# Performance work log

Measured on AMD Instinct MI355X. Metric: run time of the kernel, lower is better.

## Reference

```python
"""Two-layer interleaved hybrid trunk for a chunk-streaming encoder.

Layer i uses token mixer (i mod 2): 0 -> HGRN2 gated linear recurrence with state
expansion (chunkwise form), 1 -> FoX forgetting attention (softmax attention with a
cumulative log-forget-gate bias, swept in 128-query blocks). Each layer is
    x <- x + W_out( mixer(RMSNorm(x)) * silu(gate) )
where the layer's single combined input projection produces all mixer streams plus
the SiLU gate path (Mamba-style widened branch, no separate channel mixer).
A final RMSNorm is applied to the residual stream.

Inputs:
  x          (BATCH, SEQ, D_MODEL)
  norm_w     (DEPTH, D_MODEL)                pre-norm gains
  w_in_a     (N_A, D_MODEL, 4*D_INNER)       HGRN2 [q | f | i | gate]
  lb_logits  (N_A+1, HGRN_KEY)               forget lower-bound logits (shared across HGRN2 layers)
  o_norm_a   (N_A, D_INNER)                  HGRN2 per-head output RMSNorm gains
  w_out_a    (N_A, D_INNER, D_MODEL)
  w_in_b     (N_B, D_MODEL, 4*D_INNER+N_HEADS) FoX [q | k | v | gate | forget logits]
  b_f        (N_B, N_HEADS)                  FoX forget-gate biases
  w_out_b    (N_B, D_INNER, D_MODEL)
  final_norm (D_MODEL,)
Output: (BATCH, SEQ, D_MODEL)
"""
import math
import jax, jax.numpy as jnp
from jax import lax

D_MODEL = 4096
BATCH = 2
SEQ = 4096
DEPTH = 2

CHUNK = 64
N_MIXERS = 2
EXPAND = 2
D_INNER = EXPAND * D_MODEL
HEAD_DIM = 128
N_HEADS = D_INNER // HEAD_DIM
HGRN_EXPAND = 128
HGRN_KEY = N_HEADS * HGRN_EXPAND
HGRN_BLOCK = CHUNK // 4
Q_BLOCK = 2 * CHUNK
N_A = (DEPTH + 1) // 2
N_B = DEPTH // 2
EPS = 1e-6


def rms_norm(x, w):
    xf = x.astype(jnp.float32)
    y = xf * lax.rsqrt(jnp.mean(xf * xf, axis=-1, keepdims=True) + EPS)
    return (y * w.astype(jnp.float32)).astype(x.dtype)


def hgrn2_chunkwise(q, k, v, log_f):
    """S_t = diag(f_t) S_{t-1} + k_t outer v_t ; o_t = S_t^T q_t, computed blockwise.
    q, k, log_f: (B,S,H,DK) float32; v: (B,S,H,DV) float32 -> (B,S,H,DV)."""
    B, S, H, DK = q.shape
    DV = v.shape[-1]
    L = HGRN_BLOCK
    N = S // L

    def to_blocks(t):
        return t.reshape(B, N, L, H, t.shape[-1]).transpose(1, 0, 3, 2, 4)

    qb, kb, vb, gb = (to_blocks(t) for t in (q, k, v, log_f))
    mask = jnp.tril(jnp.ones((L, L), dtype=bool))

    def step(state, xs):
        qc, kc, vc, gc = xs
        G = jnp.cumsum(gc, axis=-2)
        q_dec = qc * jnp.exp(G)
        k_inv = kc * jnp.exp(-G)
        scores = jnp.where(mask, jnp.einsum('bhtd,bhsd->bhts', q_dec, k_inv), 0.0)
        o = (jnp.einsum('bhts,bhsv->bhtv', scores, vc)
             + jnp.einsum('bhtd,bhdv->bhtv', q_dec, state))
        G_last = G[:, :, -1:, :]
        k_end = kc * jnp.exp(G_last - G)
        state = (jnp.exp(G_last[:, :, 0, :])[..., None] * state
                 + jnp.einsum('bhsd,bhsv->bhdv', k_end, vc))
        return state, o

    state0 = jnp.zeros((B, H, DK, DV), jnp.float32)
    _, o = lax.scan(step, state0, (qb, kb, vb, gb))
    return o.transpose(1, 0, 3, 2, 4).reshape(B, S, H, DV)


def hgrn2_mixer(h, w_in, o_norm, lb):
    """h: (B,S,D) -> gated branch output (B,S,D_INNER). lb: (HGRN_KEY,) lower bound."""
    B, S, _ = h.shape
    proj = jnp.einsum('bsd,de->bse', h, w_in)
    q, f, i, gate = jnp.split(proj, 4, axis=-1)
    forget = lb + (1.0 - lb) * jax.nn.sigmoid(f.astype(jnp.float32))
    k = 1.0 - forget
    log_f = jnp.log(forget)
    qh = jax.nn.silu(q.astype(jnp.float32)).reshape(B, S, N_HEADS, HGRN_EXPAND)
    kh = k.reshape(B, S, N_HEADS, HGRN_EXPAND)
    gh = log_f.reshape(B, S, N_HEADS, HGRN_EXPAND)
    vh = i.astype(jnp.float32).reshape(B, S, N_HEADS, HEAD_DIM)
    o = hgrn2_chunkwise(qh, kh, vh, gh)
    o = o * lax.rsqrt(jnp.mean(o * o, axis=-1, keepdims=True) + EPS)
    o = o.reshape(B, S, D_INNER) * o_norm.astype(jnp.float32)
    return (o * jax.nn.silu(gate.astype(jnp.float32))).astype(h.dtype)


def fox_mixer(h, w_in, b_f):
    """Forgetting attention: logit[t,s] = q_t.k_s/sqrt(d) + c_t - c_s, s <= t,
    c = cumsum(log sigmoid(w_f.x + b_f)). h: (B,S,D) -> (B,S,D_INNER)."""
    B, S, _ = h.shape
    proj = jnp.einsum('bsd,de->bse', h, w_in)
    q, k, v, gate = jnp.split(proj[..., :4 * D_INNER], 4, axis=-1)
    f_logit = proj[..., 4 * D_INNER:].astype(jnp.float32) + b_f.astype(jnp.float32)
    c = jnp.cumsum(jax.nn.log_sigmoid(f_logit), axis=1).transpose(0, 2, 1)
    qh = q.reshape(B, S, N_HEADS, HEAD_DIM)
    kh = k.reshape(B, S, N_HEADS, HEAD_DIM)
    vh = v.reshape(B, S, N_HEADS, HEAD_DIM)
    scale = 1.0 / math.sqrt(HEAD_DIM)
    outs = []
    for start in range(0, S, Q_BLOCK):
        end = start + Q_BLOCK
        logits = jnp.einsum('bqhd,bkhd->bhqk', qh[:, start:end], kh[:, :end]).astype(jnp.float32) * scale
        logits = logits + c[:, :, start:end, None] - c[:, :, None, :end]
        q_pos = start + jnp.arange(Q_BLOCK)[:, None]
        k_pos = jnp.arange(end)[None, :]
        logits = jnp.where(q_pos >= k_pos, logits, -jnp.inf)
        p = jax.nn.softmax(logits, axis=-1)
        outs.append(jnp.einsum('bhqk,bkhd->bqhd', p.astype(vh.dtype), vh[:, :end]))
    o = jnp.concatenate(outs, axis=1).reshape(B, S, D_INNER)
    return (o.astype(jnp.float32) * jax.nn.silu(gate.astype(jnp.float32))).astype(h.dtype)


def setup_inputs(seed: int = 0) -> dict:
    key = jax.random.key(seed)
    ks = jax.random.split(key, 12)
    f32 = jnp.float32
    x = jax.random.normal(ks[0], (BATCH, SEQ, D_MODEL), f32)
    norm_w = 1.0 + 0.02 * jax.random.normal(ks[1], (DEPTH, D_MODEL), f32)
    w_in_a = jax.random.normal(ks[2], (N_A, D_MODEL, 4 * D_INNER), f32) * D_MODEL ** -0.5
    lb_logits = 0.5 * jax.random.normal(ks[3], (N_A + 1, HGRN_KEY), f32)
    o_norm_a = 1.0 + 0.02 * jax.random.normal(ks[4], (N_A, D_INNER), f32)
    w_out_a = jax.random.normal(ks[5], (N_A, D_INNER, D_MODEL), f32) * D_INNER ** -0.5
    w_in_b = jax.random.normal(ks[6], (N_B, D_MODEL, 4 * D_INNER + N_HEADS), f32) * D_MODEL ** -0.5
    b_f = jax.random.uniform(ks[7], (N_B, N_HEADS), f32, 1.0, 4.0)
    w_out_b = jax.random.normal(ks[8], (N_B, D_INNER, D_MODEL), f32) * D_INNER ** -0.5
    final_norm = 1.0 + 0.02 * jax.random.normal(ks[9], (D_MODEL,), f32)
    return {"x": x, "norm_w": norm_w, "w_in_a": w_in_a, "lb_logits": lb_logits,
            "o_norm_a": o_norm_a, "w_out_a": w_out_a, "w_in_b": w_in_b, "b_f": b_f,
            "w_out_b": w_out_b, "final_norm": final_norm}


def reference(x, norm_w, w_in_a, lb_logits, o_norm_a, w_out_a, w_in_b, b_f, w_out_b, final_norm):
    lower_bounds = jnp.cumsum(jax.nn.softmax(lb_logits.astype(jnp.float32), axis=0), axis=0)
    for i in range(DEPTH):
        h = rms_norm(x, norm_w[i])
        j = i // N_MIXERS
        if i % N_MIXERS == 0:
            y = hgrn2_mixer(h, w_in_a[j], o_norm_a[j], lower_bounds[j])
            x = x + jnp.einsum('bse,ed->bsd', y, w_out_a[j])
        else:
            y = fox_mixer(h, w_in_b[j], b_f[j])
            x = x + jnp.einsum('bse,ed->bsd', y, w_out_b[j])
    return rms_norm(x, final_norm)
```

## Files before the change

### kernel.hip

```cpp
#include <hip/hip_runtime.h>
#include <cstdio>
#include <cstdint>

constexpr int NB = 2, SEQ = 4096, D = 4096, DI = 8192, NH = 64, HD = 128;
constexpr int M = NB * SEQ;
constexpr int LDP = 4 * DI;
constexpr int NWB = 4 * DI + NH;
constexpr float EPS = 1e-6f;
namespace pg8 {
#define PG8_LAS __attribute__((address_space(3)))
typedef unsigned short bf16_t;
typedef short bf16x8 __attribute__((ext_vector_type(8)));
typedef float f32x4 __attribute__((ext_vector_type(4)));
typedef unsigned u32x4 __attribute__((ext_vector_type(4)));
constexpr int BM = 256, BK = 64, HALF = 128, HTB = HALF * BK * 2  , STAGE_BYTES = 8 * HTB, NXCD = 8, WGM = 8;

__host__ __device__ __forceinline__ int lds_byte(int r, int c) { const int st = (r >> 4) * 2 + (c >> 5), rr = r & 15, cc = c & 31, ob = rr * 64 + cc * 2; return st * 1024 + (ob ^ (((ob >> 9) & 1) << 5)); }
__host__ __device__ __forceinline__ void stage_rc(int b, int& R, int& C) { const int st = b / 1024, sb = b % 1024, swz = sb ^ (((sb >> 9) & 1) << 5); R = (st >> 1) * 16 + swz / 64; C = (st & 1) * 32 + (swz % 64) / 2; }
__host__ __device__ __forceinline__ int perm32(int rho) { const int n = rho >> 4, i = rho & 15; return 8 * (i >> 2) + 4 * n + (i & 3); }

struct Unit { int pm, pn; };
struct Gemm { const bf16_t* A; const bf16_t* Bt; int M, N, K, pad; };

struct StaticOrder {
    int nM, nN, nwg, G, c;
    __host__ __device__ void init(int M, int N, int G_, int c_) { nM = M / BM; nN = N / BM; nwg = nM * nN; G = G_; c = c_; }
    __host__ __device__ bool next(int i, Unit& u) const {
        const long L = (long)i * G + c; if (L >= nwg) return false;
        int wgid = (int)L; { const int q = nwg / NXCD, r = nwg % NXCD, xcd = wgid % NXCD, off = wgid / NXCD; wgid = (xcd < r ? xcd * (q + 1) : r * (q + 1) + (xcd - r) * q) + off; }
        const int nig = WGM * nN, gid = wgid / nig, fm = gid * WGM, gsz = (nM - fm) < WGM ? (nM - fm) : WGM;
        u.pm = fm + ((wgid % nig) % gsz); u.pn = (wgid % nig) / gsz; return true;
    }
    __device__ __forceinline__ void a_ready(const Unit&) const {}
    __device__ __forceinline__ void done(const Unit&) const {}
};

__device__ __forceinline__ unsigned cvt_pk_bf16(float lo, float hi) { unsigned r; asm volatile("v_cvt_pk_bf16_f32 %0, %1, %2" : "=v"(r) : "v"(lo), "v"(hi)); return r; }
__device__ __forceinline__ float silu_f(float x) { return x * __builtin_amdgcn_rcpf(1.0f + __builtin_amdgcn_exp2f(-1.4426950408889634f * x)); }

template <int LAYER> struct EpiAct {
    static constexpr bool PERM = true, AFTER_DRAIN = false;
    bf16_t* O; const float* lbl; int ldc, pad;
    __device__ __forceinline__ void operator()(const f32x4 (&acc)[2][2][4][2], const Unit& u, int wr, int wc, int fr, int fq) const {
        const int sec = u.pn >> 5;
        const int row0 = u.pm * BM + wr * 64 + fr, col0 = u.pn * BM + wc * 32 + 8 * fq;
        const int mode = (LAYER == 0) ? ((sec == 0 || sec == 3) ? 1 : (sec == 1 ? 2 : 0)) : (sec == 3 ? 1 : 0);
        if (mode == 2) {
            float lb[2][8], om[2][8];
#pragma unroll
            for (int bj = 0; bj < 2; ++bj) { const int c = col0 + bj * HALF - 8192;
                const f32x4 a0 = *(const f32x4*)(lbl + c), a1 = *(const f32x4*)(lbl + c + 4), b0 = *(const f32x4*)(lbl + 8192 + c), b1 = *(const f32x4*)(lbl + 8192 + c + 4);
#pragma unroll
                for (int e = 0; e < 4; ++e) { const float x0 = __builtin_amdgcn_rcpf(1.0f + __builtin_amdgcn_exp2f(1.4426950408889634f * (b0[e] - a0[e]))), x1 = __builtin_amdgcn_rcpf(1.0f + __builtin_amdgcn_exp2f(1.4426950408889634f * (b1[e] - a1[e])));
                    lb[bj][e] = x0; om[bj][e] = 1.0f - x0; lb[bj][4 + e] = x1; om[bj][4 + e] = 1.0f - x1; } }
#pragma unroll
            for (int ai = 0; ai < 2; ++ai)
#pragma unroll
                for (int m = 0; m < 4; ++m) { bf16_t* rowp = O + (size_t)(row0 + ai * HALF + m * 16) * ldc + col0;
#pragma unroll
                    for (int bj = 0; bj < 2; ++bj) { float v[8];
#pragma unroll
                        for (int e = 0; e < 8; ++e) { const float f = acc[ai][bj][m][e >> 2][e & 3];
                            const float sg = __builtin_amdgcn_rcpf(1.0f + __builtin_amdgcn_exp2f(-1.4426950408889634f * f));
                            v[e] = 0.6931471805599453f * __builtin_amdgcn_logf(lb[bj][e] + om[bj][e] * sg); }
                        u32x4 w; w.x = cvt_pk_bf16(v[0], v[1]); w.y = cvt_pk_bf16(v[2], v[3]); w.z = cvt_pk_bf16(v[4], v[5]); w.w = cvt_pk_bf16(v[6], v[7]);
                        *(u32x4*)(rowp + bj * HALF) = w; } }
        } else if (mode == 1) {
#pragma unroll
            for (int ai = 0; ai < 2; ++ai)
#pragma unroll
                for (int m = 0; m < 4; ++m) { bf16_t* rowp = O + (size_t)(row0 + ai * HALF + m * 16) * ldc + col0;
#pragma unroll
                    for (int bj = 0; bj < 2; ++bj) { float v[8];
#pragma unroll
                        for (int e = 0; e < 8; ++e) v[e] = silu_f(acc[ai][bj][m][e >> 2][e & 3]);
                        u32x4 w; w.x = cvt_pk_bf16(v[0], v[1]); w.y = cvt_pk_bf16(v[2], v[3]); w.z = cvt_pk_bf16(v[4], v[5]); w.w = cvt_pk_bf16(v[6], v[7]);
                        *(u32x4*)(rowp + bj * HALF) = w; } }
        } else {
#pragma unroll
            for (int ai = 0; ai < 2; ++ai)
#pragma unroll
                for (int m = 0; m < 4; ++m) { bf16_t* rowp = O + (size_t)(row0 + ai * HALF + m * 16) * ldc + col0;
#pragma unroll
                    for (int bj = 0; bj < 2; ++bj) { const f32x4 v0 = acc[ai][bj][m][0], v1 = acc[ai][bj][m][1];
                        u32x4 w; w.x = cvt_pk_bf16(v0[0], v0[1]); w.y = cvt_pk_bf16(v0[2], v0[3]); w.z = cvt_pk_bf16(v1[0], v1[1]); w.w = cvt_pk_bf16(v1[2], v1[3]);
                        *(u32x4*)(rowp + bj * HALF) = w; } }
        }
    }
};
struct EpiRes {
    static constexpr bool PERM = false, AFTER_DRAIN = false;
    const float* base; float* out; int ldc, pad;
    __device__ __forceinline__ void operator()(const f32x4 (&acc)[2][2][4][2], const Unit& u, int wr, int wc, int fr, int fq) const {
        const int row0 = u.pm * BM + wr * 64 + fr, col0 = u.pn * BM + wc * 32 + 4 * fq;
#pragma unroll
        for (int ai = 0; ai < 2; ++ai)
#pragma unroll
            for (int m = 0; m < 4; ++m) { const size_t off = (size_t)(row0 + ai * HALF + m * 16) * ldc + col0;
#pragma unroll
                for (int bj = 0; bj < 2; ++bj)
#pragma unroll
                    for (int n = 0; n < 2; ++n) { const f32x4 bs = *(const f32x4*)(base + off + bj * HALF + n * 16); *(f32x4*)(out + off + bj * HALF + n * 16) = bs + acc[ai][bj][m][n]; }
                asm volatile("" ::: "memory"); }
    }
};
template <class Epi, class Sched, bool ALIGN_EPI = false, bool SP2 = false>
__device__ __forceinline__ void gemm_phase(PG8_LAS unsigned char* lds, const Gemm g, const Sched& S, const Epi& E) {
    const int tid = threadIdx.x, wid = __builtin_amdgcn_readfirstlane(tid >> 6), lane = tid & 63, wr = wid >> 2, wc = wid & 3, fr = lane & 15, fq = lane >> 4;
    const int K = g.K, nt = K / BK;
    unsigned voffA[2], voffB[2];
#pragma unroll
    for (int i = 0; i < 2; ++i) { int R, C; stage_rc(tid * 16 + i * 8192, R, C); const int Rb = Epi::PERM ? ((R & ~31) + perm32(R & 31)) : R;
        voffA[i] = (unsigned)(R * K + C) * 2u; voffB[i] = (unsigned)(Rb * K + C) * 2u; }
    const size_t kstep = (size_t)(BK * 2);
    const size_t hstep = (size_t)HALF * K * 2;
    const size_t tstep = 2 * hstep;
    const unsigned ldsw = (unsigned)wid * 1024u;
    const int aoff = lds_byte(wr * 64 + fr, fq * 8), boff = lds_byte(wc * 32 + fr, fq * 8);
#define PG8_SA(b, h) (((b) * 2 + (h)) * HTB)
#define PG8_SB(b, h) ((4 + (b) * 2 + (h)) * HTB)
#define PG8_STAGE(bufoff, gbase, voff) do { _Pragma("unroll") for (int _i = 0; _i < 2; ++_i) \
        __builtin_amdgcn_global_load_lds((const unsigned*)((const char*)(gbase) + (voff)[_i]), (PG8_LAS unsigned*)(lds + (bufoff) + ldsw + _i * 8192), 16, 0, 0); } while (0)
#define PG8_LDA(dst, b, h) do { _Pragma("unroll") for (int m = 0; m < 4; ++m) _Pragma("unroll") for (int k = 0; k < 2; ++k) dst[m][k] = *(const PG8_LAS bf16x8*)(lds + PG8_SA(b, h) + aoff + m * 2048 + k * 1024); } while (0)
#define PG8_LDB(dst, b, h) do { _Pragma("unroll") for (int n = 0; n < 2; ++n) _Pragma("unroll") for (int k = 0; k < 2; ++k) dst[n][k] = *(const PG8_LAS bf16x8*)(lds + PG8_SB(b, h) + boff + n * 2048 + k * 1024); } while (0)
#define PG8_MMA(ai, bj, At, Bt) do { __builtin_amdgcn_s_setprio(1); _Pragma("unroll") for (int m = 0; m < 4; ++m) _Pragma("unroll") for (int n = 0; n < 2; ++n) _Pragma("unroll") for (int k = 0; k < 2; ++k) \
        acc[ai][bj][m][n] = __builtin_amdgcn_mfma_f32_16x16x32_bf16(Bt[n][k], At[m][k], acc[ai][bj][m][n], 0, 0, 0); __builtin_amdgcn_s_setprio(0); } while (0)
#define PG8_WAIT_V(n) asm volatile("s_waitcnt vmcnt(" #n ")" ::: "memory")
#define PG8_WAIT_L(n) asm volatile("s_waitcnt lgkmcnt(" #n ")" ::: "memory")
#define PG8_BAR __builtin_amdgcn_s_barrier()
#define PG8_SCHED __builtin_amdgcn_sched_barrier(0)
    Unit cur, nxt; int ui = 0;
    if (!S.next(0, cur)) return;
    f32x4 acc[2][2][4][2];
#pragma unroll
    for (int a = 0; a < 2; ++a)
#pragma unroll
        for (int b = 0; b < 2; ++b)
#pragma unroll
            for (int m = 0; m < 4; ++m)
#pragma unroll
                for (int n = 0; n < 2; ++n) acc[a][b][m][n] = (f32x4){0.f, 0.f, 0.f, 0.f};
    bf16x8 At[4][2], B0[2][2], B1[2][2];
    const char* cA = (const char*)g.A + (size_t)cur.pm * tstep; const char* cB = (const char*)g.Bt + (size_t)cur.pn * tstep;
    S.a_ready(cur);
    if constexpr (SP2) {
        PG8_STAGE(PG8_SB(0, 0), cB, voffB); PG8_STAGE(PG8_SB(0, 1), cB + hstep, voffB); PG8_STAGE(PG8_SA(0, 0), cA, voffA); PG8_STAGE(PG8_SA(0, 1), cA + hstep, voffA);
        if (wr == 1) PG8_BAR;
        PG8_WAIT_V(2); PG8_BAR;
        PG8_STAGE(PG8_SB(1, 0), cB + kstep, voffB); PG8_STAGE(PG8_SA(1, 0), cA + kstep, voffA); PG8_STAGE(PG8_SB(1, 1), cB + hstep + kstep, voffB);
        PG8_WAIT_V(6); PG8_BAR;
    } else {
        PG8_STAGE(PG8_SB(0, 0), cB, voffB); PG8_STAGE(PG8_SA(0, 0), cA, voffA); PG8_STAGE(PG8_SB(0, 1), cB + hstep, voffB); PG8_STAGE(PG8_SA(0, 1), cA + hstep, voffA);
        if (wr == 1) PG8_BAR;
        PG8_WAIT_V(4); PG8_BAR;
        PG8_STAGE(PG8_SB(1, 0), cB + kstep, voffB); PG8_STAGE(PG8_SA(1, 0), cA + kstep, voffA); PG8_STAGE(PG8_SB(1, 1), cB + hstep + kstep, voffB);
        PG8_WAIT_V(6); PG8_BAR;
    }
    for (;;) {
        const bool has_next = S.next(ui + 1, nxt);
        const char* nA = has_next ? (const char*)g.A + (size_t)nxt.pm * tstep : cA; const char* nB = has_next ? (const char*)g.Bt + (size_t)nxt.pn * tstep : cB;
        for (int t = 0; t < nt; t += 2) {
            const bool last = (t == nt - 2);
            const char* a1 = cA + (size_t)(t + 1) * kstep;
            const char* a2 = last ? nA : cA + (size_t)(t + 2) * kstep; const char* b2 = last ? nB : cB + (size_t)(t + 2) * kstep;
            const char* a3 = a2 + kstep; const char* b3 = b2 + kstep;
            if (last && has_next) S.a_ready(nxt);
            if constexpr (SP2) {
            PG8_LDB(B0, 0, 0); PG8_LDB(B1, 0, 1); PG8_SCHED; PG8_LDA(At, 0, 0); PG8_STAGE(PG8_SA(1, 1), a1 + hstep, voffA);
            PG8_WAIT_V(8); PG8_WAIT_L(0); PG8_BAR; PG8_MMA(0, 0, At, B0); PG8_MMA(0, 1, At, B1); PG8_BAR; PG8_SCHED;
            PG8_LDA(At, 0, 1); PG8_STAGE(PG8_SB(0, 0), b2, voffB); PG8_STAGE(PG8_SB(0, 1), b2 + hstep, voffB); PG8_STAGE(PG8_SA(0, 0), a2, voffA);
            PG8_WAIT_V(8); PG8_WAIT_L(0); PG8_BAR; PG8_MMA(1, 0, At, B0); PG8_MMA(1, 1, At, B1); PG8_BAR; PG8_SCHED;
            PG8_LDB(B0, 1, 0); PG8_LDB(B1, 1, 1); PG8_SCHED; PG8_LDA(At, 1, 0); PG8_STAGE(PG8_SA(0, 1), a2 + hstep, voffA);
            PG8_WAIT_V(8); PG8_WAIT_L(0); PG8_BAR; PG8_MMA(0, 0, At, B0); PG8_MMA(0, 1, At, B1); PG8_BAR; PG8_SCHED;
            PG8_LDA(At, 1, 1); PG8_STAGE(PG8_SB(1, 0), b3, voffB); PG8_STAGE(PG8_SB(1, 1), b3 + hstep, voffB); PG8_STAGE(PG8_SA(1, 0), a3, voffA);
            PG8_WAIT_V(8); PG8_WAIT_L(0); PG8_BAR; PG8_MMA(1, 0, At, B0); PG8_MMA(1, 1, At, B1); PG8_BAR; PG8_SCHED;
            } else {
            PG8_LDB(B0, 0, 0); PG8_SCHED; PG8_LDA(At, 0, 0); PG8_STAGE(PG8_SA(1, 1), a1 + hstep, voffA);
            PG8_WAIT_L(8); PG8_BAR; PG8_WAIT_L(0); PG8_MMA(0, 0, At, B0); PG8_BAR; PG8_SCHED;
            PG8_LDB(B1, 0, 1); PG8_STAGE(PG8_SB(0, 0), b2, voffB);
            PG8_BAR; PG8_WAIT_L(0); PG8_MMA(0, 1, At, B1); PG8_BAR;
            PG8_LDA(At, 0, 1); PG8_STAGE(PG8_SA(0, 0), a2, voffA);
            PG8_BAR; PG8_WAIT_L(0); PG8_MMA(1, 0, At, B0); PG8_BAR; PG8_SCHED;
            PG8_STAGE(PG8_SB(0, 1), b2 + hstep, voffB);
            PG8_WAIT_V(6); PG8_BAR; PG8_MMA(1, 1, At, B1); PG8_BAR;
            PG8_LDB(B0, 1, 0); PG8_SCHED; PG8_LDA(At, 1, 0); PG8_STAGE(PG8_SA(0, 1), a2 + hstep, voffA);
            PG8_WAIT_L(8); PG8_BAR; PG8_WAIT_L(0); PG8_MMA(0, 0, At, B0); PG8_BAR; PG8_SCHED;
            PG8_LDB(B1, 1, 1); PG8_STAGE(PG8_SB(1, 0), b3, voffB);
            PG8_BAR; PG8_WAIT_L(0); PG8_MMA(0, 1, At, B1); PG8_BAR;
            PG8_LDA(At, 1, 1); PG8_STAGE(PG8_SA(1, 0), a3, voffA);
            PG8_BAR; PG8_WAIT_L(0); PG8_MMA(1, 0, At, B0); PG8_BAR; PG8_SCHED;
            PG8_STAGE(PG8_SB(1, 1), b3 + hstep, voffB);
            PG8_WAIT_V(6); PG8_BAR; PG8_MMA(1, 1, At, B1); PG8_BAR;
            }
        }
        if constexpr (ALIGN_EPI) { if (wr == 0) PG8_BAR; }
        if constexpr (!Epi::AFTER_DRAIN) { E(acc, cur, wr, wc, fr, fq); S.done(cur); }
        if (!has_next) break;
#pragma unroll
        for (int a = 0; a < 2; ++a)
#pragma unroll
            for (int b = 0; b < 2; ++b)
#pragma unroll
                for (int m = 0; m < 4; ++m)
#pragma unroll
                    for (int n = 0; n < 2; ++n) acc[a][b][m][n] = (f32x4){0.f, 0.f, 0.f, 0.f};
        cur = nxt; cA = nA; cB = nB; ++ui;
        if constexpr (ALIGN_EPI) { if (wr == 1) PG8_BAR; }
    }
    PG8_WAIT_V(0);
    if constexpr (!ALIGN_EPI) { if (wr == 0) PG8_BAR; }
    PG8_BAR;
    if constexpr (Epi::AFTER_DRAIN) { E.fused(acc, cur, wr, wc, fr, fq, lds, wid, lane); S.done(cur); }
#undef PG8_SA
#undef PG8_SB
#undef PG8_STAGE
#undef PG8_LDA
#undef PG8_LDB
#undef PG8_MMA
#undef PG8_WAIT_V
#undef PG8_WAIT_L
#undef PG8_BAR
#undef PG8_SCHED
}
}

#define LAS __attribute__((address_space(3)))
typedef unsigned short bf16;
typedef unsigned v4u __attribute__((ext_vector_type(4)));
typedef unsigned v2u __attribute__((ext_vector_type(2)));
typedef float f32x4 __attribute__((ext_vector_type(4)));
__device__ __forceinline__ unsigned pk2(float lo, float hi) { unsigned r; asm volatile("v_cvt_pk_bf16_f32 %0, %1, %2" : "=v"(r) : "v"(lo), "v"(hi)); return r; }
__device__ __forceinline__ float bf2f(unsigned short b) { return __uint_as_float(((unsigned)b) << 16); }
__device__ __forceinline__ float bflo(unsigned w) { return __uint_as_float(w << 16); }
__device__ __forceinline__ float bfhi(unsigned w) { return __uint_as_float(w & 0xffff0000u); }
__device__ __forceinline__ float wave_sum(float v) {
#pragma unroll
    for (int o = 1; o < 64; o <<= 1) v += __shfl_xor(v, o);
    return v;
}
__device__ __forceinline__ float wave_max(float v) {
#pragma unroll
    for (int o = 1; o < 64; o <<= 1) v = fmaxf(v, __shfl_xor(v, o));
    return v;
}

__device__ __forceinline__ void transpose_tile(const float* W, size_t ldw, int K, int k0, int n0, bf16* WT, int nbase, LAS unsigned* scr, int lane) {
    const int g = lane & 15, ks = lane >> 4;
#pragma unroll
    for (int i = 0; i < 8; ++i) {
        const int k = k0 + 8 * i + 2 * ks;
        const f32x4 a = *(const f32x4*)(W + (size_t)k * ldw + n0 + 4 * g), b = *(const f32x4*)(W + (size_t)(k + 1) * ldw + n0 + 4 * g);
#pragma unroll
        for (int j = 0; j < 4; ++j) scr[(4 * g + j) * 33 + 4 * i + ks] = pk2(a[j], b[j]);
    }
    asm volatile("s_waitcnt lgkmcnt(0)" ::: "memory");
    const int c = lane & 7;
#pragma unroll
    for (int r = 0; r < 8; ++r) { const int n = 8 * r + (lane >> 3);
        v4u o; o.x = scr[n * 33 + 4 * c]; o.y = scr[n * 33 + 4 * c + 1]; o.z = scr[n * 33 + 4 * c + 2]; o.w = scr[n * 33 + 4 * c + 3];
        *(v4u*)(WT + (size_t)(n0 - nbase + n) * K + k0 + 8 * c) = o; }
    asm volatile("s_waitcnt lgkmcnt(0)" ::: "memory");
}
__device__ __forceinline__ void rms_row_bf16(const float* xrow, const float* w, bf16* orow, int lane) {
    const f32x4* xr = (const f32x4*)xrow + lane; const f32x4* wr = (const f32x4*)w + lane;
    f32x4 v[16]; float s = 0.f;
#pragma unroll
    for (int j = 0; j < 16; ++j) { v[j] = xr[64 * j]; s += (v[j].x * v[j].x + v[j].y * v[j].y) + (v[j].z * v[j].z + v[j].w * v[j].w); }
    const float rs = 1.0f / sqrtf(wave_sum(s) * (1.0f / D) + EPS);
    v2u* o8 = (v2u*)orow + lane;
#pragma unroll
    for (int j = 0; j < 16; ++j) { const f32x4 g = wr[64 * j]; v2u o; o.x = pk2(v[j].x * rs * g.x, v[j].y * rs * g.y); o.y = pk2(v[j].z * rs * g.z, v[j].w * rs * g.w); o8[64 * j] = o; }
}
__device__ __forceinline__ void rms_row_f32(const float* xrow, const float* w, float* orow, int lane) {
    const f32x4* xr = (const f32x4*)xrow + lane; const f32x4* wr = (const f32x4*)w + lane;
    f32x4 v[16]; float s = 0.f;
#pragma unroll
    for (int j = 0; j < 16; ++j) { v[j] = xr[64 * j]; s += (v[j].x * v[j].x + v[j].y * v[j].y) + (v[j].z * v[j].z + v[j].w * v[j].w); }
    const float rs = 1.0f / sqrtf(wave_sum(s) * (1.0f / D) + EPS);
    f32x4* o = (f32x4*)orow + lane;
#pragma unroll
    for (int j = 0; j < 16; ++j) { const f32x4 g = wr[64 * j]; o[64 * j] = (f32x4){v[j].x * rs * g.x, v[j].y * rs * g.y, v[j].z * rs * g.z, v[j].w * rs * g.w}; }
}

constexpr size_t MiB = 1u << 20;
constexpr size_t WS_CTL = 0;
constexpr size_t WS_WA  = 1 * MiB;
constexpr size_t WS_WB  = WS_WA + 256 * MiB;
constexpr size_t WS_WF  = WS_WB + 256 * MiB;
constexpr size_t WS_WOA = WS_WF + 1 * MiB;
constexpr size_t WS_WOB = WS_WOA + 64 * MiB;
constexpr size_t WS_HB  = WS_WOB + 64 * MiB;
constexpr size_t WS_X1  = WS_HB + 64 * MiB;
constexpr size_t WS_P   = WS_X1 + 128 * MiB;
constexpr size_t WS_Y   = WS_P + 512 * MiB;
constexpr size_t WS_LS  = WS_Y + 128 * MiB;
constexpr size_t WS_C   = WS_LS + 2 * MiB;
constexpr size_t WS_END = WS_C + 2 * MiB;

__device__ __forceinline__ void prologue_phase(LAS unsigned char* lds, const float* x, const float* norm_w, const float* w_in_a, const float* w_out_a, const float* w_in_b, const float* w_out_b,
                                               unsigned char* ws, int vcu, int G, int wave, int lane) {
    LAS unsigned* scr = (LAS unsigned*)(lds + wave * 8448);
    const int gw = vcu * 8 + wave, NGW = G * 8;
    bf16* WA = (bf16*)(ws + WS_WA); bf16* WB = (bf16*)(ws + WS_WB); bf16* WF = (bf16*)(ws + WS_WF); bf16* WOA = (bf16*)(ws + WS_WOA); bf16* WOB = (bf16*)(ws + WS_WOB);
    constexpr int T_IN = (D / 64) * (LDP / 64);
    constexpr int T_F = (D / 64) * 1;
    constexpr int T_OUT = (DI / 64) * (D / 64);
    constexpr int NT = 2 * T_IN + T_F + 2 * T_OUT;
    for (int it = gw; it < NT; it += NGW) {
        int r = it;
        if (r < T_IN) { const int kb = r / (LDP / 64), nb = r % (LDP / 64); transpose_tile(w_in_a, LDP, D, kb * 64, nb * 64, WA, 0, scr, lane); continue; } r -= T_IN;
        if (r < T_IN) { const int kb = r / (LDP / 64), nb = r % (LDP / 64); transpose_tile(w_in_b, NWB, D, kb * 64, nb * 64, WB, 0, scr, lane); continue; } r -= T_IN;
        if (r < T_F) { transpose_tile(w_in_b, NWB, D, r * 64, LDP, WF, LDP, scr, lane); continue; } r -= T_F;
        if (r < T_OUT) { const int kb = r / (D / 64), nb = r % (D / 64); transpose_tile(w_out_a, D, DI, kb * 64, nb * 64, WOA, 0, scr, lane); continue; } r -= T_OUT;
        { const int kb = r / (D / 64), nb = r % (D / 64); transpose_tile(w_out_b, D, DI, kb * 64, nb * 64, WOB, 0, scr, lane); }
    }
    bf16* HB = (bf16*)(ws + WS_HB);
    for (int m = gw; m < M; m += NGW) rms_row_bf16(x + (size_t)m * D, norm_w, HB + (size_t)m * D, lane);
}


namespace scan {
typedef short s16x4 __attribute__((ext_vector_type(4)));
typedef short bf16x8 __attribute__((ext_vector_type(8)));
typedef float f32x4 __attribute__((ext_vector_type(4)));
typedef unsigned u32x2 __attribute__((ext_vector_type(2)));
constexpr int R = 4, NSTEP = SEQ / 16;
constexpr int RAW = 0, QDT = R * 16384, KIT = QDT + 4096, KE = KIT + 4096, DEC = KE + 4096, SSQ = DEC + 512, LDS_BYTES = SSQ + 1024;
constexpr float L2E = 1.4426950408889634f;
__device__ __forceinline__ s16x4 trd(LAS const unsigned char* p) { return __builtin_bit_cast(s16x4, __builtin_amdgcn_ds_read_tr16_b64_v4i16((LAS s16x4*)p)); }
__device__ __forceinline__ s16x4 pk4(float a, float b, float c, float d) { u32x2 w; w.x = pk2(a, b); w.y = pk2(c, d); return __builtin_bit_cast(s16x4, w); }
__device__ __forceinline__ bf16x8 cat8(s16x4 a, s16x4 b) { return __builtin_shufflevector(a, b, 0, 1, 2, 3, 4, 5, 6, 7); }
#define SC_BAR() do { asm volatile("" ::: "memory"); __builtin_amdgcn_s_barrier(); asm volatile("" ::: "memory"); } while (0)

__device__ __forceinline__ void scan_unit(LAS unsigned char* lds, const bf16* __restrict__ P, const float* __restrict__ onw, bf16* __restrict__ Y, int bh) {
    const int tid = threadIdx.x, wid = __builtin_amdgcn_readfirstlane(tid >> 6), lane = tid & 63, n = lane & 15, g = lane >> 4, tq = n >> 2, tp = n & 3;
    const int b = bh / NH, h = bh % NH;
    const bf16* base = P + (size_t)b * SEQ * LDP + h * HD;
    size_t goff[2]; int ldst[2];
#pragma unroll
    for (int ii = 0; ii < 2; ++ii) { const int i = 2 * wid + ii, ti = i >> 2, rg = i & 3, row = 4 * rg + (lane >> 4), pc = lane & 15, c = pc ^ ((row & 7) << 1);
        const int sec = (ti == 0) ? 1 : ((ti == 1) ? 0 : ti);
        goff[ii] = (size_t)row * LDP + (size_t)sec * DI + c * 8; ldst[ii] = ti * 4096 + rg * 1024; }
#define SC_DMA(step) do { const int st_ = (step) < NSTEP ? (step) : NSTEP - 1; const int sl_ = ((step) & (R - 1)) * 16384; _Pragma("unroll") for (int ii = 0; ii < 2; ++ii) \
        __builtin_amdgcn_global_load_lds((const unsigned*)(base + (size_t)st_ * 16 * LDP + goff[ii]), (LAS unsigned*)(lds + RAW + sl_ + ldst[ii]), 16, 0, 0); } while (0)
    const int rrow = 4 * g + tq;
    const int rtr = rrow * 256 + ((2 * wid + (tp >> 1)) ^ ((rrow & 7) << 1)) * 16 + 8 * (tp & 1);
    const int rsg = n * 256 + ((2 * wid + (g >> 1)) ^ ((n & 7) << 1)) * 16 + 8 * (g & 1);
    const int wq = (16 * wid + n) * 32 + g * 8;
    const int wk = (g >> 1) * 2048 + (16 * wid + n) * 16 + (g & 1) * 8;
    const int rqt = (4 * g + tq) * 32 + 8 * tp;
    const int rke = (g >> 1) * 2048 + n * 16 + (g & 1) * 8;
    const int rdec = (4 * g) * 4;
    s16x4 ltri; { short one = (short)0x3F80; ltri[0] = (4 * g + 0 <= n) ? one : (short)0; ltri[1] = (4 * g + 1 <= n) ? one : (short)0; ltri[2] = (4 * g + 2 <= n) ? one : (short)0; ltri[3] = (4 * g + 3 <= n) ? one : (short)0; }
    const f32x4 gain = *(const f32x4*)(onw + h * HD + 16 * wid + 4 * g);
    f32x4 S[8];
#pragma unroll
    for (int t = 0; t < 8; ++t) S[t] = (f32x4){0.f, 0.f, 0.f, 0.f};
    f32x4 oprev = (f32x4){0.f, 0.f, 0.f, 0.f};
    SC_DMA(0); SC_DMA(1); SC_DMA(2);
    for (int st = 0; st <= NSTEP; ++st) {
        if (st < 3) asm volatile("s_waitcnt vmcnt(4) lgkmcnt(0)" ::: "memory"); else asm volatile("s_waitcnt vmcnt(6) lgkmcnt(0)" ::: "memory");
        SC_BAR();
        const LAS unsigned char* raw = lds + RAW + (st & (R - 1)) * 16384;
        if (st < NSTEP) {
            const s16x4 lfB = trd(raw + rtr), qsB = trd(raw + 4096 + rtr);
            f32x4 G = __builtin_amdgcn_mfma_f32_16x16x16bf16_1k(ltri, lfB, (f32x4){0.f, 0.f, 0.f, 0.f}, 0, 0, 0);
            const float Glast = __shfl(G[3], 48 + n);
            float qd[4], ki[4], ke[4];
#pragma unroll
            for (int j = 0; j < 4; ++j) { const float lf = bf2f((unsigned short)lfB[j]), qs = bf2f((unsigned short)qsB[j]);
                const float E = __builtin_amdgcn_exp2f(G[j] * L2E), Ei = __builtin_amdgcn_exp2f(-G[j] * L2E), Ee = __builtin_amdgcn_exp2f((Glast - G[j]) * L2E);
                const float kk = 1.0f - __builtin_amdgcn_exp2f(lf * L2E);
                qd[j] = qs * E; ki[j] = kk * Ei; ke[j] = kk * Ee; }
            *(LAS s16x4*)(lds + QDT + wq) = pk4(qd[0], qd[1], qd[2], qd[3]);
            *(LAS s16x4*)(lds + KIT + wq) = pk4(ki[0], ki[1], ki[2], ki[3]);
            *(LAS s16x4*)(lds + KE + wk) = pk4(ke[0], ke[1], ke[2], ke[3]);
            if (g == 0) *(LAS float*)(lds + DEC + (16 * wid + n) * 4) = __builtin_amdgcn_exp2f(Glast * L2E);
        }
        if (st > 0) {
            const LAS unsigned char* rawp = lds + RAW + ((st - 1) & (R - 1)) * 16384;
            const LAS unsigned char* sq = lds + SSQ + ((st - 1) & 1) * 512 + n * 32;
            const f32x4 a = *(const LAS f32x4*)sq, c = *(const LAS f32x4*)(sq + 16);
            const float tot = ((a[0] + a[1]) + (a[2] + a[3])) + ((c[0] + c[1]) + (c[2] + c[3]));
            const float rs = 1.0f / sqrtf(tot * (1.0f / HD) + EPS);
            const s16x4 sgv = *(const LAS s16x4*)(rawp + 3 * 4096 + rsg);
            const float y0 = oprev[0] * rs * gain[0] * bf2f((unsigned short)sgv[0]), y1 = oprev[1] * rs * gain[1] * bf2f((unsigned short)sgv[1]);
            const float y2 = oprev[2] * rs * gain[2] * bf2f((unsigned short)sgv[2]), y3 = oprev[3] * rs * gain[3] * bf2f((unsigned short)sgv[3]);
            u32x2 w; w.x = pk2(y0, y1); w.y = pk2(y2, y3);
            *(u32x2*)(Y + (size_t)(b * SEQ + 16 * (st - 1) + n) * DI + h * HD + 16 * wid + 4 * g) = w;
        }
        if (st == NSTEP) break;
        asm volatile("s_waitcnt lgkmcnt(0)" ::: "memory");
        SC_BAR();
        SC_DMA(st + 3);
        s16x4 qf[8], kf[8];
#pragma unroll
        for (int t = 0; t < 8; ++t) { qf[t] = trd(lds + QDT + rqt + 512 * t); kf[t] = trd(lds + KIT + rqt + 512 * t); }
        const s16x4 vf = trd(raw + 2 * 4096 + rtr);
        f32x4 sc = (f32x4){0.f, 0.f, 0.f, 0.f};
#pragma unroll
        for (int u = 0; u < 4; ++u) sc = __builtin_amdgcn_mfma_f32_16x16x32_bf16(cat8(kf[2 * u], kf[2 * u + 1]), cat8(qf[2 * u], qf[2 * u + 1]), sc, 0, 0, 0);
#pragma unroll
        for (int j = 0; j < 4; ++j) sc[j] = (4 * g + j <= n) ? sc[j] : 0.f;
        f32x4 o = (f32x4){0.f, 0.f, 0.f, 0.f};
#pragma unroll
        for (int u = 0; u < 4; ++u) { const s16x4 s0 = pk4(S[2 * u][0], S[2 * u][1], S[2 * u][2], S[2 * u][3]), s1 = pk4(S[2 * u + 1][0], S[2 * u + 1][1], S[2 * u + 1][2], S[2 * u + 1][3]);
            o = __builtin_amdgcn_mfma_f32_16x16x32_bf16(cat8(s0, s1), cat8(qf[2 * u], qf[2 * u + 1]), o, 0, 0, 0); }
        o = __builtin_amdgcn_mfma_f32_16x16x16bf16_1k(vf, pk4(sc[0], sc[1], sc[2], sc[3]), o, 0, 0, 0);
#pragma unroll
        for (int t = 0; t < 8; ++t) { const s16x4 kef = *(const LAS s16x4*)(lds + KE + rke + 256 * t); const f32x4 dv = *(const LAS f32x4*)(lds + DEC + rdec + 64 * t);
            S[t] = __builtin_amdgcn_mfma_f32_16x16x16bf16_1k(kef, vf, S[t] * dv, 0, 0, 0); }
        float ss = (o[0] * o[0] + o[1] * o[1]) + (o[2] * o[2] + o[3] * o[3]);
        ss += __shfl_xor(ss, 16); ss += __shfl_xor(ss, 32);
        if (g == 0) *(LAS float*)(lds + SSQ + (st & 1) * 512 + (n * 8 + wid) * 4) = ss;
        oprev = o;
    }
    asm volatile("s_waitcnt vmcnt(0) lgkmcnt(0)" ::: "memory");
    SC_BAR();
#undef SC_DMA
}
#undef SC_BAR
}

namespace fox {
enum { ORDER_NATURAL = 0, ORDER_REVERSED = 1, ORDER_PAIRED = 2, ORDER_XCD = 4 };
constexpr int B = NB, H = NH, HKV = NH, SQ = SEQ, SKV = SEQ, D = HD, QOFF = 0, WINDOW = SEQ;
constexpr int LDQ = LDP, LDO = DI;
constexpr float THR = 8.f;
constexpr int ORDER = ORDER_PAIRED | ORDER_XCD;
constexpr bool WSKIP = false;
constexpr float ISCALE = 11.313708498984761f;
constexpr int STG_ROW = 272;
constexpr float SCALE = 0.08838834764831845f;
constexpr int NW = 8, QBLK = 32, KVBLK = 64, QB = NW * QBLK;
constexpr int SHM_V = KVBLK * D * 2, SHM_K = KVBLK * D * 2;
constexpr int LDS_BYTES = 2 * SHM_V + 2 * SHM_K + NW * 64 * 4;
constexpr int C_OFF = LDS_BYTES, STG_OFF = C_OFF + SEQ * 4;
static_assert(D == 128 && SQ % QB == 0 && SKV % KVBLK == 0 && H % HKV == 0 && QOFF >= 0 && QOFF + SQ <= SKV && WINDOW >= 1, "geometry");

using bf16 = unsigned short;
typedef short bf16x8 __attribute__((ext_vector_type(8)));
typedef short s16x4 __attribute__((ext_vector_type(4)));
typedef float f32x16 __attribute__((ext_vector_type(16)));
typedef float f32x4 __attribute__((ext_vector_type(4)));
typedef unsigned u32x4 __attribute__((ext_vector_type(4)));
template <class A, class Bt> struct same_t { static constexpr bool v = false; };
template <class A> struct same_t<A, A> { static constexpr bool v = true; };

#define KSWZ(row, colB) ((row) * 256 + ((colB) ^ (((row) & 7) << 4)))
#define SBAR() __builtin_amdgcn_sched_barrier(0)
__device__ __forceinline__ int v_st(int k, int c) { const int kk = (k & ~0xC) | ((k & 4) << 1) | ((k & 8) >> 1); return ((kk >> 3) * 4 + (c >> 5)) * 512 + ((kk & 7) * 32 + (c & 31)) * 2; }
__device__ __forceinline__ int v_rd_base(int lane) { return ((lane & 3) << 3) | (((lane >> 2) & 3) << 6) | (((lane >> 4) & 1) << 5) | (((lane >> 5) & 1) << 8); }
constexpr int v_rd_off(int d0, int ks, int half) { return d0 * 512 + ks * 4096 + half * 2048; }
__device__ __forceinline__ int crow(int r, int hi) { return (r & 3) + 8 * (r >> 2) + 4 * hi; }
__device__ __forceinline__ unsigned cvtpk(float lo, float hi) {
    unsigned r; asm volatile("v_cvt_pk_bf16_f32 %0, %1, %2" : "=v"(r) : "v"(lo), "v"(hi)); return r;
}
__device__ __forceinline__ bf16x8 pack8(f32x4 a, f32x4 b) {
    u32x4 w = {cvtpk(a[0], a[1]), cvtpk(a[2], a[3]), cvtpk(b[0], b[1]), cvtpk(b[2], b[3])};
    return *reinterpret_cast<bf16x8*>(&w);
}
template <class T> __device__ __forceinline__ bf16x8 load8(const T* p) {
    if constexpr (same_t<T, float>::v) { return pack8(*(const f32x4*)p, *(const f32x4*)(p + 4)); }
    else { return *reinterpret_cast<const bf16x8*>(p); }
}
__device__ __forceinline__ void mask_tile(f32x16& p0, f32x16& p1, int dq, unsigned W) {
    const float NEG = -__builtin_inff();
#pragma unroll
    for (int r = 0; r < 16; ++r) {
        const int c = (r & 3) + 8 * (r >> 2);
        if ((unsigned)(dq - c) >= W) p0[r] = NEG;
        if ((unsigned)(dq - c - 32) >= W) p1[r] = NEG;
    }
}
__device__ __forceinline__ void partialSM(f32x16& p0, f32x16& p1, float& m_reg, float& mn, float& alpha) {
    float pmax = p0[0]; for (int r = 1; r < 16; ++r) pmax = fmaxf(pmax, p0[r]); for (int r = 0; r < 16; ++r) pmax = fmaxf(pmax, p1[r]);
    { auto rr = __builtin_amdgcn_permlane32_swap(__float_as_uint(pmax), __float_as_uint(pmax), false, false);
      pmax = fmaxf(__uint_as_float(rr[0]), __uint_as_float(rr[1])); }
    constexpr float C2 = 1.4426950408889634f * SCALE;
    if (__builtin_expect(__all((pmax - m_reg) * SCALE <= THR), 1)) { mn = m_reg; alpha = 1.f; }
    else { mn = fmaxf(m_reg, pmax); alpha = __builtin_amdgcn_exp2f((m_reg - mn) * C2); m_reg = mn; }
    const float mnL = -mn * C2;
    for (int r = 0; r < 16; ++r) p0[r] = fmaf(p0[r], C2, mnL); for (int r = 0; r < 16; ++r) p1[r] = fmaf(p1[r], C2, mnL);
    for (int r = 0; r < 16; ++r) p0[r] = __builtin_amdgcn_exp2f(p0[r]);
}
__device__ __forceinline__ void finishSM(f32x16& p0, f32x16& p1, float alpha, float& l_reg, bf16x8& pa0, bf16x8& pa1, bf16x8& pa2, bf16x8& pa3) {
    for (int r = 0; r < 16; ++r) p1[r] = __builtin_amdgcn_exp2f(p1[r]);
    float ps = 0; for (int r = 0; r < 16; ++r) ps += p0[r]; for (int r = 0; r < 16; ++r) ps += p1[r];
    { auto rr = __builtin_amdgcn_permlane32_swap(__float_as_uint(ps), __float_as_uint(ps), false, false);
      ps = __uint_as_float(rr[0]) + __uint_as_float(rr[1]); }
    l_reg = l_reg * alpha + ps;
#define PK4(P, B_, OUT) do { unsigned a0 = cvtpk(P[B_+0], P[B_+1]), a1 = cvtpk(P[B_+2], P[B_+3]);                          \
        unsigned b0 = cvtpk(P[B_+4], P[B_+5]), b1 = cvtpk(P[B_+6], P[B_+7]);                                             \
        auto r0 = __builtin_amdgcn_permlane32_swap(a0, b0, false, false); auto r1 = __builtin_amdgcn_permlane32_swap(a1, b1, false, false); \
        u32x4 w = {r0[0], r1[0], r0[1], r1[1]}; OUT = *reinterpret_cast<bf16x8*>(&w); } while (0)
    PK4(p0, 0, pa0); PK4(p0, 8, pa1); PK4(p1, 0, pa2); PK4(p1, 8, pa3);
#undef PK4
}
__device__ __forceinline__ void bias_tile(f32x16& p0, f32x16& p1, const float* cl, int kb, int hi) {
    const f32x4* cp = (const f32x4*)(cl + kb + 4 * hi);
#pragma unroll
    for (int j = 0; j < 4; ++j) { const f32x4 c0 = cp[2 * j], c1 = cp[8 + 2 * j];
#pragma unroll
        for (int e = 0; e < 4; ++e) { p0[4 * j + e] = fmaf(c0[e], -ISCALE, p0[4 * j + e]); p1[4 * j + e] = fmaf(c1[e], -ISCALE, p1[4 * j + e]); } }
}
template <int KB, bool SK>
__device__ __forceinline__ void qkt(f32x16& p0, f32x16& p1, const char* K_lds, int r32, int hi, const bf16x8* qr, bool act) {
    if (SK && !act) { const float NEG = -__builtin_inff();
#pragma unroll
        for (int r = 0; r < 16; ++r) { p0[r] = NEG; p1[r] = NEG; } return; }
    p0 = f32x16{}; p1 = f32x16{};
    const char* kb[4];
#pragma unroll
    for (int dd = 0; dd < 4; ++dd) kb[dd] = K_lds + KB * SHM_K + KSWZ(r32, (dd * 16 + hi * 8) * 2);
#pragma unroll
    for (int d0 = 0; d0 < 8; ++d0) { const char* a = kb[d0 & 3] + (d0 >> 2) * 128;
        bf16x8 b0 = *reinterpret_cast<const bf16x8*>(a);
        bf16x8 b1 = *reinterpret_cast<const bf16x8*>(a + 32 * 256);
        p0 = __builtin_amdgcn_mfma_f32_32x32x16_bf16(b0, qr[d0], p0, 0, 0, 0);
        p1 = __builtin_amdgcn_mfma_f32_32x32x16_bf16(b1, qr[d0], p1, 0, 0, 0); }
}
template <int VB, bool SK>
__device__ __forceinline__ void pv_tile(f32x16* o, int vb0, bf16x8 pa0, bf16x8 pa1, bf16x8 pa2, bf16x8 pa3, bool act) {
    if (SK && !act) return;
#define TRRD(dst, off) asm volatile("ds_read_b64_tr_b16 %0, %1 offset:%2" : "=&v"(dst) : "v"(vb0), "i"(off) : "memory")
#define PV_D0(d0) do { s16x4 l0, l1, l2, l3, h0, h1, h2, h3; constexpr int b_ = VB * SHM_V + v_rd_off(d0, 0, 0);     \
        TRRD(l0, b_); TRRD(h0, b_ + 2048); TRRD(l1, b_ + 4096); TRRD(h1, b_ + 6144); TRRD(l2, b_ + 8192); TRRD(h2, b_ + 10240); TRRD(l3, b_ + 12288); TRRD(h3, b_ + 14336); \
        asm volatile("s_waitcnt lgkmcnt(0)" ::: "memory"); SBAR();                 \
        o[d0] = __builtin_amdgcn_mfma_f32_32x32x16_bf16(pa0, (bf16x8){l0[0], l0[1], l0[2], l0[3], h0[0], h0[1], h0[2], h0[3]}, o[d0], 0, 0, 0);   \
        o[d0] = __builtin_amdgcn_mfma_f32_32x32x16_bf16(pa1, (bf16x8){l1[0], l1[1], l1[2], l1[3], h1[0], h1[1], h1[2], h1[3]}, o[d0], 0, 0, 0);   \
        o[d0] = __builtin_amdgcn_mfma_f32_32x32x16_bf16(pa2, (bf16x8){l2[0], l2[1], l2[2], l2[3], h2[0], h2[1], h2[2], h2[3]}, o[d0], 0, 0, 0);   \
        o[d0] = __builtin_amdgcn_mfma_f32_32x32x16_bf16(pa3, (bf16x8){l3[0], l3[1], l3[2], l3[3], h3[0], h3[1], h3[2], h3[3]}, o[d0], 0, 0, 0); } while (0)
    PV_D0(0); PV_D0(1); PV_D0(2); PV_D0(3);
#undef PV_D0
#undef TRRD
}

template <class TIn, class TOut> struct BlockRef { const TIn* Q; const TIn* K; const TIn* V; const TIn* G; TOut* O; int P0; };
template <class TIn> struct Seam {
    bf16x8 qr[8];
    bf16x8 st_v0, st_v1, st_k0, st_k1; f32x4 sf0, sf1, sf2, sf3;
    f32x4 tq[16];
};
__device__ __forceinline__ int swa_jlo(int P0, int W) { const int lowk = P0 - W + 1; return lowk > 0 ? lowk / KVBLK : 0; }
__device__ __forceinline__ int swa_jhi(int P0, int skv) { int j = (P0 + QB - 1) / KVBLK + 1; return j > skv / KVBLK ? skv / KVBLK : j; }
#define ROW(p, k0, rr) ((p) + (size_t)((k0) + (rr)) * LDQ + sc)
#define VMW() asm volatile("s_waitcnt vmcnt(0)" ::: "memory")
#define VMWN(n) asm volatile("s_waitcnt vmcnt(%0)" :: "i"(n) : "memory")
#define SLOAD_H(Kp, Vp, k0) do { const char* kb__ = (const char*)((Kp) + (size_t)(k0) * LDQ); const char* vb__ = (const char*)((Vp) + (size_t)(k0) * LDQ);     \
                         S.st_v0 = *(const bf16x8*)(vb__ + svoff); S.st_v1 = *(const bf16x8*)(vb__ + (size_t)32 * LDQ * 2 + svoff);              \
                         S.st_k0 = *(const bf16x8*)(kb__ + svoff); S.st_k1 = *(const bf16x8*)(kb__ + (size_t)32 * LDQ * 2 + svoff); } while (0)
#define SWRITE_HK(bf) do { *(bf16x8*)(K_lds + (bf) * SHM_K + kws) = S.st_k0; *(bf16x8*)(K_lds + (bf) * SHM_K + kws + 32 * 256) = S.st_k1; } while (0)
#define SWRITE_HV(bf) do { *(bf16x8*)(V_lds + (bf) * SHM_V + vst0) = S.st_v0; *(bf16x8*)(V_lds + (bf) * SHM_V + vst1) = S.st_v1; } while (0)
#define SWRITE_H(bf) do { SWRITE_HV(bf); SWRITE_HK(bf); } while (0)
#define SLOAD_F(p, k0) do { S.sf0 = *(const f32x4*)ROW(p, k0, sr); S.sf1 = *(const f32x4*)(ROW(p, k0, sr) + 4);                \
                            S.sf2 = *(const f32x4*)ROW(p, k0, 32 + sr); S.sf3 = *(const f32x4*)(ROW(p, k0, 32 + sr) + 4); } while (0)
#define SWRITE_KF(bf) do { *(bf16x8*)(K_lds + (bf) * SHM_K + kws) = pack8(S.sf0, S.sf1); *(bf16x8*)(K_lds + (bf) * SHM_K + kws + 32 * 256) = pack8(S.sf2, S.sf3); } while (0)
#define SWRITE_VF(bf) do { *(bf16x8*)(V_lds + (bf) * SHM_V + vst0) = pack8(S.sf0, S.sf1); *(bf16x8*)(V_lds + (bf) * SHM_V + vst1) = pack8(S.sf2, S.sf3); } while (0)
template <class TIn, class TOut>
__device__ __forceinline__ void causal_swa_prime(const BlockRef<TIn, TOut>& cur, int skv, int W, char* lds, Seam<TIn>& S) {
    constexpr bool F32 = same_t<TIn, float>::v;
    const int tid = threadIdx.x, wid = __builtin_amdgcn_readfirstlane(tid >> 6), lane = tid & 63, r32 = lane & 31, hi = lane >> 5;
    const int sr = tid >> 4, sc = (tid & 15) * 8, kws = KSWZ(sr, sc * 2); char* K_lds = lds + 2 * SHM_V;
    const unsigned svoff = (unsigned)(sr * LDQ + sc) * 2u, qvoff = (unsigned)(r32 * LDQ + hi * 8) * 2u;
    const int kb0 = (swa_jhi(cur.P0, skv) - 1) * KVBLK; (void)W;
    for (int d0 = 0; d0 < 8; ++d0) S.qr[d0] = *(const bf16x8*)((const char*)(cur.Q + (size_t)(wid * QBLK) * LDQ) + d0 * 32 + qvoff);
    if constexpr (F32) { SLOAD_F((const float*)cur.K, kb0); VMW(); SWRITE_KF(0); SBAR(); SLOAD_F((const float*)cur.V, kb0); }
    else { SLOAD_H(cur.K, cur.V, kb0); VMW(); SWRITE_HK(0); }
    __syncthreads();
}
template <class TIn, class TOut>
__device__ __forceinline__ void causal_swa_block(const BlockRef<TIn, TOut>& cur, const BlockRef<TIn, TOut>& nxt, int skv, int W, char* lds, Seam<TIn>& S) {
    constexpr bool F32 = same_t<TIn, float>::v;
    const int tid = threadIdx.x, wid = __builtin_amdgcn_readfirstlane(tid >> 6), lane = tid & 63, r32 = lane & 31, hi = lane >> 5;
    const int j_lo = swa_jlo(cur.P0, W);
    int j_hi = (cur.P0 + QB - 1) / KVBLK + 1; if (j_hi > skv / KVBLK) j_hi = skv / KVBLK;
    const int NT = j_hi - j_lo;
    const int kbn = (swa_jhi(nxt.P0, skv) - 1) * KVBLK;
    const int qlo = cur.P0 + wid * QBLK, qm = qlo + r32 - 4 * hi;
    char* V_lds = lds; char* K_lds = lds + 2 * SHM_V;
    const float* cl = (const float*)(lds + C_OFF);
    float* ws = (float*)(lds + 2 * SHM_V + 2 * SHM_K) + wid * 64; float* li_l = ws, * al_l = ws + 32;
    float m_reg = -1e30f, l_reg = 0; f32x16 o[4] = {};
    const int sr = tid >> 4, sc = (tid & 15) * 8, vst0 = v_st(sr, sc), vst1 = v_st(32 + sr, sc), kws = KSWZ(sr, sc * 2);
    const unsigned svoff = (unsigned)(sr * LDQ + sc) * 2u, qvoff = (unsigned)(r32 * LDQ + hi * 8) * 2u;
    const int vb0 = (int)(uintptr_t)V_lds + v_rd_base(lane);
    const TIn* Kh = cur.K; const TIn* Vh = cur.V;
#define RESC(a) do { if (__any((a) < 1.f)) { if (hi == 0) al_l[r32] = (a); asm volatile("s_waitcnt lgkmcnt(0)" ::: "memory");              \
                     for (int d_ = 0; d_ < 4; ++d_) for (int r = 0; r < 16; ++r) o[d_][r] *= al_l[crow(r, hi)]; } } while (0)
#define KBASE(t) ((j_hi - 1 - (t)) * KVBLK)
#define ACT(t) (KBASE(t) <= qlo + QBLK - 1 && KBASE(t) + KVBLK - 1 >= qlo - W + 1)
#define MASKT(P0_, P1_, t) do { const int kb_ = KBASE(t); bias_tile(P0_, P1_, cl, kb_, hi); if ((!SK || ACT(t)) && (kb_ + KVBLK - 1 > qlo || kb_ <= qlo + QBLK - 1 - W)) mask_tile(P0_, P1_, qm - kb_, (unsigned)W); } while (0)
    constexpr int NQL = F32 ? 16 : 8;
    constexpr bool SK = WSKIP && !F32;
#define SEAM_K0() do { VMWN(NQL); if constexpr (F32) { SWRITE_KF(0); SBAR(); SLOAD_F((const float*)nxt.V, kbn); } else { SWRITE_HK(0); } SBAR(); } while (0)
    f32x16 pA0, pA1, pB0, pB1; float mnA, mnB, alA, alB; bf16x8 pa0, pa1, pa2, pa3;
    if constexpr (F32) { VMW(); SWRITE_VF(0); SBAR(); } else { SWRITE_HV(0); SBAR(); }
    if (NT > 1) { if constexpr (F32) SLOAD_F((const float*)Kh, KBASE(1)); else SLOAD_H(Kh, Vh, KBASE(1)); }
    SBAR(); qkt<0, SK>(pA0, pA1, K_lds, r32, hi, S.qr, ACT(0));
    if constexpr (F32) { if (NT > 1) { VMW(); SWRITE_KF(1); SBAR(); SLOAD_F((const float*)Vh, KBASE(1)); } }
    MASKT(pA0, pA1, 0); partialSM(pA0, pA1, m_reg, mnA, alA);
    if (NT > 1) { VMW(); if constexpr (F32) { SWRITE_VF(1); SBAR(); if (NT > 2) SLOAD_F((const float*)Kh, KBASE(2)); } else SWRITE_H(1); }
    __syncthreads();
#define HALF_STEP(PX0, PX1, mnX, alX, PY0, PY1, alY, t, KB, VB, SB) do {                                                      \
        SBAR(); qkt<KB, SK>(PX0, PX1, K_lds, r32, hi, S.qr, ACT(t));                                             \
        finishSM(PY0, PY1, alY, l_reg, pa0, pa1, pa2, pa3); SBAR();                                                           \
        if ((t) + 1 < NT) { if constexpr (F32) { VMW(); SWRITE_KF(SB); SBAR(); SLOAD_F((const float*)Vh, KBASE((t) + 1)); }  \
                            else { SLOAD_H(Kh, Vh, KBASE((t) + 1)); } SBAR(); }                                               \
        pv_tile<VB, SK>(o, vb0, pa0, pa1, pa2, pa3, ACT((t) - 1)); MASKT(PX0, PX1, (t)); partialSM(PX0, PX1, m_reg, mnX, alX);                                        \
        __syncthreads();                                                                                                      \
        if ((t) + 1 < NT) { VMW(); if constexpr (F32) { SWRITE_VF(SB); SBAR(); if ((t) + 2 < NT) SLOAD_F((const float*)Kh, KBASE((t) + 2)); } \
                            else { SWRITE_H(SB); } }                                                                          \
        RESC(alX); __syncthreads(); } while (0)
    for (int t = 1; t + 1 < NT; t += 2) {
        HALF_STEP(pB0, pB1, mnB, alB, pA0, pA1, alA, t, 1, 0, 0);
        HALF_STEP(pA0, pA1, mnA, alA, pB0, pB1, alB, t + 1, 0, 1, 1);
    }
    const bool even = (NT & 1) == 0;
    if (even) { SBAR(); qkt<1, SK>(pB0, pB1, K_lds, r32, hi, S.qr, ACT(NT - 1)); SBAR(); }
#define QROW(e) (nxt.Q + (size_t)(wid * QBLK + r32) * LDQ + ((e) >> 1) * 16 + hi * 8 + ((e) & 1) * 4)
    if constexpr (F32) { SLOAD_F((const float*)nxt.K, kbn); SBAR();
#pragma unroll
        for (int e = 0; e < 8; ++e) S.tq[e] = *(const f32x4*)QROW(e); }
    else { SLOAD_H(nxt.K, nxt.V, kbn); SBAR();
#pragma unroll
        for (int d0 = 0; d0 < 8; ++d0) S.qr[d0] = *(const bf16x8*)((const char*)(nxt.Q + (size_t)(wid * QBLK) * LDQ) + d0 * 32 + qvoff); }
    SBAR();
    finishSM(pA0, pA1, alA, l_reg, pa0, pa1, pa2, pa3); SBAR();
    if constexpr (F32) {
#pragma unroll
        for (int e = 8; e < 16; ++e) S.tq[e] = *(const f32x4*)QROW(e); SBAR(); }
#undef QROW
    pv_tile<0, SK>(o, vb0, pa0, pa1, pa2, pa3, ACT(even ? NT - 2 : NT - 1));
    if (even) { MASKT(pB0, pB1, NT - 1); partialSM(pB0, pB1, m_reg, mnB, alB); __syncthreads(); RESC(alB);
        finishSM(pB0, pB1, alB, l_reg, pa0, pa1, pa2, pa3); SBAR(); pv_tile<1, SK>(o, vb0, pa0, pa1, pa2, pa3, ACT(NT - 1)); }
    SBAR(); SEAM_K0();
    if (hi == 0) li_l[r32] = l_reg; asm volatile("s_waitcnt lgkmcnt(0)" ::: "memory");
    float rli[16];
#pragma unroll
    for (int r = 0; r < 16; ++r) rli[r] = __builtin_amdgcn_rcpf(li_l[crow(r, hi)]);
    { char* stg = lds + STG_OFF + wid * (QBLK * STG_ROW);
      int loff = (lane >> 4) * LDQ + (lane & 15) * 8, yoff = (lane >> 4) * LDO + (lane & 15) * 8;
      asm volatile("" : "+v"(loff), "+v"(yoff));
      const TIn* Gw = cur.G + (size_t)(wid * QBLK) * LDQ + loff; TOut* Ow = cur.O + (size_t)(wid * QBLK) * LDO + yoff;
#pragma unroll
      for (int r = 0; r < 16; ++r) { const int orow = crow(r, hi);
#pragma unroll
          for (int d0 = 0; d0 < 4; ++d0) { const float v = o[d0][r] * rli[r]; const float vn = __shfl_xor(v, 1);
              if ((r32 & 1) == 0) *(unsigned*)(stg + orow * STG_ROW + (d0 * 32 + r32) * 2) = cvtpk(v, vn); } }
      asm volatile("s_waitcnt lgkmcnt(0)" ::: "memory");
#pragma unroll
      for (int hf = 0; hf < 2; ++hf) { u32x4 gv[4];
#pragma unroll
          for (int i = 0; i < 4; ++i) gv[i] = *(const u32x4*)(Gw + (size_t)(16 * hf + 4 * i) * LDQ);
#pragma unroll
          for (int i = 0; i < 4; ++i) { const u32x4 ov = *(const u32x4*)(stg + (16 * hf + 4 * i + (lane >> 4)) * STG_ROW + (lane & 15) * 16); const u32x4 g4 = gv[i]; u32x4 w;
#pragma unroll
              for (int e = 0; e < 4; ++e) w[e] = cvtpk(__uint_as_float(ov[e] << 16) * __uint_as_float(g4[e] << 16), __uint_as_float(ov[e] & 0xffff0000u) * __uint_as_float(g4[e] & 0xffff0000u));
              *(u32x4*)(Ow + (size_t)(16 * hf + 4 * i) * LDO) = w; }
          asm volatile("" ::: "memory"); } }
    if constexpr (F32) {
#pragma unroll
        for (int d0 = 0; d0 < 8; ++d0) S.qr[d0] = pack8(S.tq[2 * d0], S.tq[2 * d0 + 1]); }
    __syncthreads();
#undef RESC
#undef KBASE
#undef ACT
#undef MASKT
#undef SEAM_K0
#undef HALF_STEP
}
#undef ROW
#undef VMW
#undef VMWN
#undef SLOAD_H
#undef SWRITE_HK
#undef SWRITE_HV
#undef SWRITE_H
#undef SLOAD_F
#undef SWRITE_KF
#undef SWRITE_VF

__host__ __device__ inline int swa_nramp(int nqb, int W, int qoff) { const int t = W - 1 - qoff; const int n = t < 0 ? 0 : t / QB + 1; return n > nqb ? nqb : n; }
__host__ __device__ inline int swa_nx(int nqb, int nramp, int order) { return (order & ORDER_PAIRED) ? (nramp + 1) / 2 + (nqb - nramp) : nqb; }
struct SwaItem { int bh, qb0, qb1; };
__device__ __forceinline__ SwaItem swa_decode(int L, int nb, int nh, int nhkv, int nqb, int nx, int nramp, int order) {
    const int G = nh / nhkv; SwaItem it; int x;
    if ((order & ORDER_XCD) && (nb * nhkv) % 8 == 0) { const int xcd = L & 7, k = L >> 3, per = G * nx, gi = k / per, r = k - gi * per;
        it.bh = (gi * 8 + xcd) * G + r / nx; x = r % nx; }
    else { it.bh = L / nx; x = L - it.bh * nx; }
    if (order & ORDER_PAIRED) { const int ns = nqb - nramp;
        if (x < ns) { it.qb0 = it.qb1 = nqb - 1 - x; } else { it.qb0 = x - ns; it.qb1 = nramp - 1 - it.qb0; } }
    else { it.qb0 = it.qb1 = ((order & 3) == ORDER_REVERSED) ? nqb - 1 - x : x; }
    return it;
}
template <class TIn, class TOut>
__device__ __forceinline__ BlockRef<TIn, TOut> swa_ref(const SwaItem& it, int pass, const TIn* Q, const TIn* K, const TIn* V, TOut* O,
                                                    int nh, int nhkv, int sq, int skv, int qoff) {
    const int qb = pass ? it.qb1 : it.qb0, kvh = it.bh / (nh / nhkv);
    BlockRef<TIn, TOut> r;
    const int b_ = it.bh / nh, h_ = it.bh % nh; (void)kvh; (void)K; (void)V;
    const TIn* rowb = Q + (size_t)b_ * sq * LDQ + h_ * D;
    r.Q = rowb + (size_t)qb * QB * LDQ; r.K = rowb + DI; r.V = rowb + 2 * DI; r.G = r.Q + 3 * DI;
    r.O = O + ((size_t)b_ * sq + (size_t)qb * QB) * LDO + h_ * D; r.P0 = qoff + qb * QB;
    return r;
}

constexpr int WT_OFF = STG_OFF + NW * QBLK * STG_ROW, ATT_LDS = WT_OFF + 64;
__device__ __forceinline__ void load_c(char* lds, const float* LS, int bh) {
    int tid = threadIdx.x; asm volatile("" : "+v"(tid));
    const int lane = tid & 63, wv = tid >> 6;
    const f32x4* src = (const f32x4*)(LS + (size_t)bh * SEQ) + 2 * tid;
    const f32x4 a = src[0], b = src[1];
    float v[8]; v[0] = a[0]; v[1] = v[0] + a[1]; v[2] = v[1] + a[2]; v[3] = v[2] + a[3]; v[4] = v[3] + b[0]; v[5] = v[4] + b[1]; v[6] = v[5] + b[2]; v[7] = v[6] + b[3];
    float inc = v[7];
#pragma unroll
    for (int o = 1; o < 64; o <<= 1) { const float t = __uint_as_float(__builtin_amdgcn_ds_bpermute(((lane - o) & 63) << 2, __float_as_uint(inc))); if (lane >= o) inc += t; }
    float* wt = (float*)(lds + WT_OFF);
    if (lane == 63) wt[wv] = inc;
    __syncthreads();
    float base = inc - v[7];
#pragma unroll
    for (int w = 0; w < 7; ++w) if (w < wv) base += wt[w];
    f32x4* dst = (f32x4*)(lds + C_OFF) + 2 * tid;
    dst[0] = (f32x4){base + v[0], base + v[1], base + v[2], base + v[3]}; dst[1] = (f32x4){base + v[4], base + v[5], base + v[6], base + v[7]};
}
__device__ __forceinline__ void attn_phase(char* lds, const bf16* P, const float* LS, bf16* Y, int blk, int nblk) {
    constexpr int nqb = SQ / QB, nramp = nqb, nx = (nramp + 1) / 2, total = nx * B * H;
    int L = blk; if (L >= total) return;
    SwaItem it = swa_decode(L, B, H, HKV, nqb, nx, nramp, ORDER); int pass = 0;
    BlockRef<bf16, bf16> cur = swa_ref<bf16, bf16>(it, 0, P, P, P, Y, H, HKV, SQ, SKV, QOFF);
    Seam<bf16> S;
    load_c(lds, LS, it.bh);
    causal_swa_prime<bf16, bf16>(cur, SKV, WINDOW, lds, S);
    for (;;) {
        const bool more_pass = pass == 0 && it.qb1 != it.qb0, more_item = L + nblk < total, last = !more_pass && !more_item;
        SwaItem itn = it; int passn = pass + 1, Ln = L;
        if (!more_pass) { passn = 0; Ln = more_item ? L + nblk : L; itn = swa_decode(Ln, B, H, HKV, nqb, nx, nramp, ORDER); }
        const BlockRef<bf16, bf16> nxt = last ? cur : swa_ref<bf16, bf16>(itn, passn, P, P, P, Y, H, HKV, SQ, SKV, QOFF);
        causal_swa_block<bf16, bf16>(cur, nxt, SKV, WINDOW, lds, S);
        if (last) break;
        if (itn.bh != it.bh) { load_c(lds, LS, itn.bh); __syncthreads(); }
        cur = nxt; it = itn; pass = passn; L = Ln;
    }
}
}

__device__ __forceinline__ void flogit_phase(const bf16* __restrict__ HB, const bf16* __restrict__ WF, const float* __restrict__ b_f, float* __restrict__ LS, int blk, int nblk) {
    typedef short bf16x8_t __attribute__((ext_vector_type(8)));
    const int tid = threadIdx.x, wid = __builtin_amdgcn_readfirstlane(tid >> 6), lane = tid & 63, n = lane & 15, g = lane >> 4;
    for (int rb = blk; rb < M / 32; rb += nblk) {
        const int r0 = rb * 32 + (wid >> 2) * 16, h0 = (wid & 3) * 16;
        const bf16x8_t* ap = (const bf16x8_t*)(HB + (size_t)(r0 + n) * D + 8 * g);
        const bf16x8_t* bp = (const bf16x8_t*)(WF + (size_t)(h0 + n) * D + 8 * g);
        f32x4 acc = (f32x4){0.f, 0.f, 0.f, 0.f};
#pragma unroll 8
        for (int k = 0; k < D / 32; ++k) acc = __builtin_amdgcn_mfma_f32_16x16x32_bf16(ap[4 * k], bp[4 * k], acc, 0, 0, 0);
        const float bias = b_f[h0 + n];
        f32x4 o;
#pragma unroll
        for (int j = 0; j < 4; ++j) { const float z = acc[j] + bias; const float e = __builtin_amdgcn_exp2f(-1.4426950408889634f * fabsf(z));
            o[j] = fminf(z, 0.f) - 0.6931471805599453f * __builtin_amdgcn_logf(1.0f + e); }
        const int row = r0 + 4 * g, b = row / SEQ, s = row % SEQ;
        *(f32x4*)(LS + ((size_t)b * NH + h0 + n) * SEQ + s) = o;
    }
}

#define XB_TMO      128
#define XB_XCNT(j)  (256  + 64 * (j))
#define XB_XSUB(j)  (1280 + 64 * (j))
#define XB_XGEN(j)  (2304 + 64 * (j))
#define XB_TOP      3328
#define XB_TOPGEN   3392
#define XCD_BAR_WORDS 3456
#define XB_SPIN_CAP (1u << 18)

__device__ __forceinline__ unsigned xb_ld(unsigned* p)              { return __hip_atomic_load(p, __ATOMIC_RELAXED, __HIP_MEMORY_SCOPE_AGENT); }
__device__ __forceinline__ unsigned xb_add(unsigned* p, unsigned v) { return __hip_atomic_fetch_add(p, v, __ATOMIC_RELAXED, __HIP_MEMORY_SCOPE_AGENT); }
__device__ __forceinline__ unsigned xb_xcc_id() { return (unsigned)__builtin_amdgcn_s_getreg((3 << 11) | 20) & 0xFu; }
#define XB_SPIN(cond, bar) do { unsigned _sp = 0; while (cond) { __builtin_amdgcn_s_sleep(1); \
    if ((++_sp & 255u) == 0u) { if (xb_ld(&(bar)[XB_TMO])) break; if (_sp > XB_SPIN_CAP) { atomicAdd(&(bar)[XB_TMO], 1u); break; } } } } while (0)

struct XcdBarrier {
    unsigned* bar; unsigned x;
    volatile LAS unsigned* st;
};

__device__ __forceinline__ XcdBarrier xcd_barrier_post(unsigned* bar, volatile LAS unsigned* st) {
    XcdBarrier b; b.bar = bar; b.x = xb_xcc_id(); b.st = st;
    if (threadIdx.x == 0) (void)xb_add(&bar[XB_XCNT(b.x)], 1u);
    return b;
}
__device__ __forceinline__ void xcd_barrier_complete(unsigned* bar, unsigned x, unsigned& nloc, unsigned& nx) {
    const unsigned G = gridDim.x * gridDim.y * gridDim.z;
    unsigned sum, cnt, mine, sp = 0u;
    for (;;) {
        sum = 0u; cnt = 0u; mine = 0u;
#pragma unroll
        for (unsigned j = 0; j < 16; ++j) { const unsigned c = xb_ld(&bar[XB_XCNT(j)]); sum += c; cnt += (c > 0u) ? 1u : 0u; mine = (j == x) ? c : mine; }
        if (sum == G) break;
        __builtin_amdgcn_s_sleep(1);
        if ((++sp & 255u) == 0u) { if (xb_ld(&bar[XB_TMO])) break; if (sp > XB_SPIN_CAP) { atomicAdd(&bar[XB_TMO], 1u); break; } }
    }
    nloc = mine > 0u ? mine : 1u; nx = cnt > 0u ? cnt : 1u;
}

__device__ __forceinline__ void xcd_barrier(const XcdBarrier& b) {
    asm volatile("s_waitcnt vmcnt(0)" ::: "memory");
    __syncthreads();
    if (threadIdx.x == 0) {
        unsigned* bar = b.bar;
        __builtin_amdgcn_s_waitcnt(0);
        unsigned nloc = b.st[0], nx = b.st[1];
        if (nloc == 0u) { xcd_barrier_complete(bar, b.x, nloc, nx); b.st[0] = nloc; b.st[1] = nx; }
        const unsigned old = xb_add(&bar[XB_XSUB(b.x)], 1u);
        const unsigned gen = old / nloc;
        if (old + 1u == (gen + 1u) * nloc) {
            __builtin_amdgcn_fence(__ATOMIC_RELEASE, "agent");
            asm volatile("s_waitcnt vmcnt(0)" ::: "memory");
            const unsigned og = xb_add(&bar[XB_TOP], 1u);
            const unsigned tg = og / nx;
            if (og + 1u == (tg + 1u) * nx) xb_add(&bar[XB_TOPGEN], 1u);
            else XB_SPIN(xb_ld(&bar[XB_TOPGEN]) == tg, bar);
            __builtin_amdgcn_fence(__ATOMIC_ACQUIRE, "agent");
            xb_add(&bar[XB_XGEN(b.x)], 1u);
            asm volatile("s_waitcnt vmcnt(0)" ::: "memory");
        } else {
            XB_SPIN(xb_ld(&bar[XB_XGEN(b.x)]) == gen, bar);
            __builtin_amdgcn_fence(__ATOMIC_ACQUIRE, "agent");
            asm volatile("s_waitcnt vmcnt(0)" ::: "memory");
        }
    }
    __syncthreads();
}

constexpr int CW_BAR = 1024;
constexpr size_t CTL_ZERO_BYTES = 32768;
constexpr int LDS_TOTAL = 163840;
constexpr int MISC_OFF = LDS_TOTAL - 64;
static_assert(fox::ATT_LDS <= MISC_OFF && scan::LDS_BYTES <= MISC_OFF && pg8::STAGE_BYTES <= MISC_OFF && 8 * 8448 <= MISC_OFF, "LDS map");
#ifndef MK_N_LAUNCHES
#define MK_N_LAUNCHES 1
#endif
constexpr int N_PHASES = 9;
struct Args { const float* in[10]; float* out; unsigned char* ws; int ph_lo, ph_hi; };
__global__ void __launch_bounds__(512, 2) mega_fwd(Args args) {
    extern __shared__ __attribute__((aligned(16))) unsigned char lds[];
    LAS unsigned char* L = (LAS unsigned char*)lds;
    volatile LAS unsigned* MISC = (volatile LAS unsigned*)(L + MISC_OFF);
    const int tid = threadIdx.x, lane = tid & 63, wave = __builtin_amdgcn_readfirstlane(tid >> 6);
    const int G = gridDim.x, bx = blockIdx.x;
    if (tid < 16) MISC[tid] = 0u;
    __syncthreads();
    unsigned char* ws = args.ws;
    XcdBarrier bar; bar.bar = (unsigned*)(ws + WS_CTL) + CW_BAR; bar.x = 0; bar.st = nullptr;
    if (MK_N_LAUNCHES != N_PHASES) bar = xcd_barrier_post((unsigned*)(ws + WS_CTL) + CW_BAR, MISC + 8);
    const float* x = args.in[0]; const float* norm_w = args.in[1]; const float* w_in_a = args.in[2]; const float* lb_logits = args.in[3]; const float* o_norm_a = args.in[4];
    const float* w_out_a = args.in[5]; const float* w_in_b = args.in[6]; const float* b_f = args.in[7]; const float* w_out_b = args.in[8]; const float* final_norm = args.in[9];
    float* out = args.out;
    bf16* WA = (bf16*)(ws + WS_WA); bf16* WB = (bf16*)(ws + WS_WB); bf16* WF = (bf16*)(ws + WS_WF); bf16* WOA = (bf16*)(ws + WS_WOA); bf16* WOB = (bf16*)(ws + WS_WOB);
    bf16* HB = (bf16*)(ws + WS_HB); float* X1 = (float*)(ws + WS_X1); bf16* P = (bf16*)(ws + WS_P); bf16* Y = (bf16*)(ws + WS_Y); float* LS = (float*)(ws + WS_LS);
    const int lo = args.ph_lo, hi = args.ph_hi;
#define IN(k) (lo <= (k) && (k) < hi)
#define SEAM(k) do { if (IN(k) && IN((k) + 1)) xcd_barrier(bar); } while (0)

    if (IN(0)) { prologue_phase(L, x, norm_w, w_in_a, w_out_a, w_in_b, w_out_b, ws, bx, G, wave, lane); }
    SEAM(0);
    if (IN(1)) { pg8::Gemm g{HB, WA, M, LDP, D, 0}; pg8::StaticOrder S; S.init(M, LDP, G, bx); pg8::EpiAct<0> E{P, lb_logits, LDP, 0};
        pg8::gemm_phase<pg8::EpiAct<0>, pg8::StaticOrder, true, true>(L, g, S, E); }
    SEAM(1);
    if (IN(2)) { for (int bh = bx; bh < NB * NH; bh += G) scan::scan_unit(L, P, o_norm_a, Y, bh); }
    SEAM(2);
    if (IN(3)) { pg8::Gemm g{Y, WOA, M, D, DI, 0}; pg8::StaticOrder S; S.init(M, D, G, bx); pg8::EpiRes E{x, X1, D, 0};
        pg8::gemm_phase<pg8::EpiRes, pg8::StaticOrder, true, true>(L, g, S, E); }
    SEAM(3);
    if (IN(4)) { const int gw = bx * 8 + wave, NGW = G * 8; for (int m = gw; m < M; m += NGW) rms_row_bf16(X1 + (size_t)m * D, norm_w + D, HB + (size_t)m * D, lane); }
    SEAM(4);
    if (IN(5)) { flogit_phase(HB, WF, b_f, LS, bx, G);
        pg8::Gemm g{HB, WB, M, LDP, D, 0}; pg8::StaticOrder S; S.init(M, LDP, G, bx); pg8::EpiAct<1> E{P, nullptr, LDP, 0};
        pg8::gemm_phase<pg8::EpiAct<1>, pg8::StaticOrder, true, true>(L, g, S, E); }
    SEAM(5);
    if (IN(6)) { fox::attn_phase((char*)lds, P, LS, Y, bx, G); }
    SEAM(6);
    if (IN(7)) { pg8::Gemm g{Y, WOB, M, D, DI, 0}; pg8::StaticOrder S; S.init(M, D, G, bx); pg8::EpiRes E{X1, out, D, 0};
        pg8::gemm_phase<pg8::EpiRes, pg8::StaticOrder, true, true>(L, g, S, E); }
    SEAM(7);
    if (IN(8)) { const int gw = bx * 8 + wave, NGW = G * 8; for (int m = gw; m < M; m += NGW) rms_row_f32(out + (size_t)m * D, final_norm, out + (size_t)m * D, lane); }
#undef IN
#undef SEAM
}

extern "C" void kernel_launch(void* const* d_in, const int* in_sizes, int n_in, void* d_out, int out_size, void* d_ws, size_t ws_size, hipStream_t stream) {
    static int grid = 0;
    if (grid == 0) {
        if (n_in != 10 || in_sizes[0] != M * D || out_size != M * D || ws_size < WS_END) { fprintf(stderr, "kernel_launch: unexpected shapes (n_in %d, in0 %d, out %d, ws %zu < %zu); nothing launched\n", n_in, n_in > 0 ? in_sizes[0] : -1, out_size, ws_size, (size_t)WS_END); grid = -1; return; }
        int dev = 0, cus = 0, per_cu = 0;
        if (hipGetDevice(&dev) != hipSuccess || hipDeviceGetAttribute(&cus, hipDeviceAttributeMultiprocessorCount, dev) != hipSuccess) { fprintf(stderr, "kernel_launch: device query failed\n"); grid = -1; return; }
        if (hipFuncSetAttribute((const void*)mega_fwd, hipFuncAttributeMaxDynamicSharedMemorySize, LDS_TOTAL) != hipSuccess) { fprintf(stderr, "kernel_launch: hipFuncSetAttribute(%d B LDS) failed\n", LDS_TOTAL); grid = -1; return; }
        if (hipOccupancyMaxActiveBlocksPerMultiprocessor(&per_cu, (const void*)mega_fwd, 512, LDS_TOTAL) != hipSuccess || per_cu < 1)
            fprintf(stderr, "kernel_launch: note: occupancy query reports %d workgroups per CU\n", per_cu);
        (void)hipGetLastError();
        grid = cus;
    }
    if (grid < 0) return;
    if (hipMemsetAsync((char*)d_ws + WS_CTL, 0, CTL_ZERO_BYTES, stream) != hipSuccess) { fprintf(stderr, "kernel_launch: hipMemsetAsync failed\n"); return; }
    Args a{};
    for (int i = 0; i < 10; ++i) a.in[i] = (const float*)d_in[i];
    a.out = (float*)d_out; a.ws = (unsigned char*)d_ws;
#if MK_N_LAUNCHES == 1
    a.ph_lo = 0; a.ph_hi = N_PHASES;
    hipLaunchKernelGGL(mega_fwd, dim3(grid), dim3(512), LDS_TOTAL, stream, a);
#else
    for (int p = 0; p < N_PHASES; ++p) { a.ph_lo = p; a.ph_hi = p + 1; hipLaunchKernelGGL(mega_fwd, dim3(grid), dim3(512), LDS_TOTAL, stream, a); }
#endif
    const hipError_t le = hipPeekAtLastError();
    if (le != hipSuccess) fprintf(stderr, "kernel_launch: launch failed: %s\n", hipGetErrorName(le));
}
```

Before: 6.146 ms.

## Head-major projection layout, deeper pipelined scan, and weight conversion overlapped with scan

The activation GEMM epilogue now writes its outputs in a head-major layout (section, batch, head, seq, 128), so the scan and FoX attention read contiguous per-head rows. The HGRN2 scan gets a deeper DMA ring (8 slots instead of 4), a double-buffered precomputed image, staggered prep across waves, and log2-domain gates that drop the ln2 scaling. Conversion of all weights except the first input projection moves out of the prologue and runs during the scan phase on workgroups the scan leaves idle. It also removes the inline-asm bf16 pack, drops the compiler fence in the residual epilogue, and adds probe and repeat macros that are off by default. The changes carry risk: the scan's wait counts and the log-base gate convention must stay consistent with how the gates are consumed downstream.

```diff
diff --git a/kernel.hip b/kernel.hip
--- a/kernel.hip
+++ b/kernel.hip
@@ -35,7 +35,9 @@
     __device__ __forceinline__ void done(const Unit&) const {}
 };
 
-__device__ __forceinline__ unsigned cvt_pk_bf16(float lo, float hi) { unsigned r; asm volatile("v_cvt_pk_bf16_f32 %0, %1, %2" : "=v"(r) : "v"(lo), "v"(hi)); return r; }
+typedef float f32x2_t __attribute__((ext_vector_type(2)));
+typedef __bf16 bf16x2_t __attribute__((ext_vector_type(2)));
+__device__ __forceinline__ unsigned cvt_pk_bf16(float lo, float hi) { f32x2_t v = {lo, hi}; bf16x2_t b = __builtin_convertvector(v, bf16x2_t); return __builtin_bit_cast(unsigned, b); }
 __device__ __forceinline__ float silu_f(float x) { return x * __builtin_amdgcn_rcpf(1.0f + __builtin_amdgcn_exp2f(-1.4426950408889634f * x)); }
 
 template <int LAYER> struct EpiAct {
@@ -45,6 +47,8 @@
         const int sec = u.pn >> 5;
         const int row0 = u.pm * BM + wr * 64 + fr, col0 = u.pn * BM + wc * 32 + 8 * fq;
         const int mode = (LAYER == 0) ? ((sec == 0 || sec == 3) ? 1 : (sec == 1 ? 2 : 0)) : (sec == 3 ? 1 : 0);
+        const int rb = row0 >> 12, rs = row0 & 4095, hh = (2 * u.pn) & 63;
+        bf16_t* hm = O + ((size_t)((sec * 2 + rb) * 64 + hh) * 4096 + rs) * 128 + wc * 32 + 8 * fq;
         if (mode == 2) {
             float lb[2][8], om[2][8];
 #pragma unroll
@@ -56,38 +60,49 @@
 #pragma unroll
             for (int ai = 0; ai < 2; ++ai)
 #pragma unroll
-                for (int m = 0; m < 4; ++m) { bf16_t* rowp = O + (size_t)(row0 + ai * HALF + m * 16) * ldc + col0;
+                for (int m = 0; m < 4; ++m) { bf16_t* rowp = hm + (size_t)(ai * HALF + m * 16) * 128;
 #pragma unroll
                     for (int bj = 0; bj < 2; ++bj) { float v[8];
 #pragma unroll
                         for (int e = 0; e < 8; ++e) { const float f = acc[ai][bj][m][e >> 2][e & 3];
                             const float sg = __builtin_amdgcn_rcpf(1.0f + __builtin_amdgcn_exp2f(-1.4426950408889634f * f));
-                            v[e] = 0.6931471805599453f * __builtin_amdgcn_logf(lb[bj][e] + om[bj][e] * sg); }
+                            v[e] = __builtin_amdgcn_logf(lb[bj][e] + om[bj][e] * sg); }
                         u32x4 w; w.x = cvt_pk_bf16(v[0], v[1]); w.y = cvt_pk_bf16(v[2], v[3]); w.z = cvt_pk_bf16(v[4], v[5]); w.w = cvt_pk_bf16(v[6], v[7]);
-                        *(u32x4*)(rowp + bj * HALF) = w; } }
+                        *(u32x4*)(rowp + (size_t)bj * (4096 * 128)) = w; } }
         } else if (mode == 1) {
 #pragma unroll
             for (int ai = 0; ai < 2; ++ai)
 #pragma unroll
-                for (int m = 0; m < 4; ++m) { bf16_t* rowp = O + (size_t)(row0 + ai * HALF + m * 16) * ldc + col0;
+                for (int m = 0; m < 4; ++m) { bf16_t* rowp = hm + (size_t)(ai * HALF + m * 16) * 128;
 #pragma unroll
                     for (int bj = 0; bj < 2; ++bj) { float v[8];
 #pragma unroll
                         for (int e = 0; e < 8; ++e) v[e] = silu_f(acc[ai][bj][m][e >> 2][e & 3]);
                         u32x4 w; w.x = cvt_pk_bf16(v[0], v[1]); w.y = cvt_pk_bf16(v[2], v[3]); w.z = cvt_pk_bf16(v[4], v[5]); w.w = cvt_pk_bf16(v[6], v[7]);
-                        *(u32x4*)(rowp + bj * HALF) = w; } }
+                        *(u32x4*)(rowp + (size_t)bj * (4096 * 128)) = w; } }
         } else {
 #pragma unroll
             for (int ai = 0; ai < 2; ++ai)
 #pragma unroll
-                for (int m = 0; m < 4; ++m) { bf16_t* rowp = O + (size_t)(row0 + ai * HALF + m * 16) * ldc + col0;
+                for (int m = 0; m < 4; ++m) { bf16_t* rowp = hm + (size_t)(ai * HALF + m * 16) * 128;
 #pragma unroll
                     for (int bj = 0; bj < 2; ++bj) { const f32x4 v0 = acc[ai][bj][m][0], v1 = acc[ai][bj][m][1];
                         u32x4 w; w.x = cvt_pk_bf16(v0[0], v0[1]); w.y = cvt_pk_bf16(v0[2], v0[3]); w.z = cvt_pk_bf16(v1[0], v1[1]); w.w = cvt_pk_bf16(v1[2], v1[3]);
-                        *(u32x4*)(rowp + bj * HALF) = w; } }
+                        *(u32x4*)(rowp + (size_t)bj * (4096 * 128)) = w; } }
         }
     }
 };
+#ifndef EPIRES_FENCE
+#define EPIRES_FENCE 0
+#endif
+struct EpiNull { static constexpr bool PERM = true, AFTER_DRAIN = false; int a, b;
+    __device__ __forceinline__ void operator()(const f32x4 (&acc)[2][2][4][2], const Unit& u, int wr, int wc, int fr, int fq) const {
+#pragma unroll
+        for (int ai = 0; ai < 2; ++ai)
+#pragma unroll
+            for (int bj = 0; bj < 2; ++bj)
+#pragma unroll
+                for (int m = 0; m < 4; ++m) asm volatile("" :: "v"(acc[ai][bj][m][0]), "v"(acc[ai][bj][m][1])); } };
 struct EpiRes {
     static constexpr bool PERM = false, AFTER_DRAIN = false;
     const float* base; float* out; int ldc, pad;
@@ -101,7 +116,7 @@
                 for (int bj = 0; bj < 2; ++bj)
 #pragma unroll
                     for (int n = 0; n < 2; ++n) { const f32x4 bs = *(const f32x4*)(base + off + bj * HALF + n * 16); *(f32x4*)(out + off + bj * HALF + n * 16) = bs + acc[ai][bj][m][n]; }
-                asm volatile("" ::: "memory"); }
+                if (EPIRES_FENCE) asm volatile("" ::: "memory"); }
     }
 };
 template <class Epi, class Sched, bool ALIGN_EPI = false, bool SP2 = false>
@@ -229,7 +244,7 @@
 typedef unsigned v4u __attribute__((ext_vector_type(4)));
 typedef unsigned v2u __attribute__((ext_vector_type(2)));
 typedef float f32x4 __attribute__((ext_vector_type(4)));
-__device__ __forceinline__ unsigned pk2(float lo, float hi) { unsigned r; asm volatile("v_cvt_pk_bf16_f32 %0, %1, %2" : "=v"(r) : "v"(lo), "v"(hi)); return r; }
+__device__ __forceinline__ unsigned pk2(float lo, float hi) { return pg8::cvt_pk_bf16(lo, hi); }
 __device__ __forceinline__ float bf2f(unsigned short b) { return __uint_as_float(((unsigned)b) << 16); }
 __device__ __forceinline__ float bflo(unsigned w) { return __uint_as_float(w << 16); }
 __device__ __forceinline__ float bfhi(unsigned w) { return __uint_as_float(w & 0xffff0000u); }
@@ -297,7 +312,10 @@
 constexpr size_t WS_C   = WS_LS + 2 * MiB;
 constexpr size_t WS_END = WS_C + 2 * MiB;
 
-__device__ __forceinline__ void prologue_phase(LAS unsigned char* lds, const float* x, const float* norm_w, const float* w_in_a, const float* w_out_a, const float* w_in_b, const float* w_out_b,
+#ifndef CONV_P0_PCT
+#define CONV_P0_PCT 0
+#endif
+__device__ __forceinline__ void prologue_phase(LAS unsigned char* lds, int part, const float* x, const float* norm_w, const float* w_in_a, const float* w_out_a, const float* w_in_b, const float* w_out_b,
                                                unsigned char* ws, int vcu, int G, int wave, int lane) {
     LAS unsigned* scr = (LAS unsigned*)(lds + wave * 8448);
     const int gw = vcu * 8 + wave, NGW = G * 8;
@@ -305,28 +323,34 @@
     constexpr int T_IN = (D / 64) * (LDP / 64);
     constexpr int T_F = (D / 64) * 1;
     constexpr int T_OUT = (DI / 64) * (D / 64);
-    constexpr int NT = 2 * T_IN + T_F + 2 * T_OUT;
-    for (int it = gw; it < NT; it += NGW) {
-        int r = it;
-        if (r < T_IN) { const int kb = r / (LDP / 64), nb = r % (LDP / 64); transpose_tile(w_in_a, LDP, D, kb * 64, nb * 64, WA, 0, scr, lane); continue; } r -= T_IN;
-        if (r < T_IN) { const int kb = r / (LDP / 64), nb = r % (LDP / 64); transpose_tile(w_in_b, NWB, D, kb * 64, nb * 64, WB, 0, scr, lane); continue; } r -= T_IN;
-        if (r < T_F) { transpose_tile(w_in_b, NWB, D, r * 64, LDP, WF, LDP, scr, lane); continue; } r -= T_F;
-        if (r < T_OUT) { const int kb = r / (D / 64), nb = r % (D / 64); transpose_tile(w_out_a, D, DI, kb * 64, nb * 64, WOA, 0, scr, lane); continue; } r -= T_OUT;
-        { const int kb = r / (D / 64), nb = r % (D / 64); transpose_tile(w_out_b, D, DI, kb * 64, nb * 64, WOB, 0, scr, lane); }
-    }
-    bf16* HB = (bf16*)(ws + WS_HB);
-    for (int m = gw; m < M; m += NGW) rms_row_bf16(x + (size_t)m * D, norm_w, HB + (size_t)m * D, lane);
-}
-
+    constexpr int T_DEF = T_OUT + T_IN + T_F + T_OUT, SPLIT = (int)((long)T_DEF * CONV_P0_PCT / 100);
+    if (part == 0) {
+        for (int it = gw; it < T_IN; it += NGW) { const int kb = it / (LDP / 64), nb = it % (LDP / 64); transpose_tile(w_in_a, LDP, D, kb * 64, nb * 64, WA, 0, scr, lane); }
+        bf16* HB = (bf16*)(ws + WS_HB);
+        for (int m = gw; m < M; m += NGW) rms_row_bf16(x + (size_t)m * D, norm_w, HB + (size_t)m * D, lane);
+    }
+    {
+        const int i0 = (part == 0) ? 0 : SPLIT, i1 = (part == 0) ? SPLIT : T_DEF;
+        for (int it = i0 + gw; it < i1; it += NGW) {
+            int r = it;
+            if (r < T_OUT) { const int kb = r / (D / 64), nb = r % (D / 64); transpose_tile(w_out_a, D, DI, kb * 64, nb * 64, WOA, 0, scr, lane); continue; } r -= T_OUT;
+            if (r < T_IN) { const int kb = r / (LDP / 64), nb = r % (LDP / 64); transpose_tile(w_in_b, NWB, D, kb * 64, nb * 64, WB, 0, scr, lane); continue; } r -= T_IN;
+            if (r < T_F) { transpose_tile(w_in_b, NWB, D, r * 64, LDP, WF, LDP, scr, lane); continue; } r -= T_F;
+            { const int kb = r / (D / 64), nb = r % (D / 64); transpose_tile(w_out_b, D, DI, kb * 64, nb * 64, WOB, 0, scr, lane); }
+        }
+    }
+}
 
 namespace scan {
 typedef short s16x4 __attribute__((ext_vector_type(4)));
 typedef short bf16x8 __attribute__((ext_vector_type(8)));
 typedef float f32x4 __attribute__((ext_vector_type(4)));
 typedef unsigned u32x2 __attribute__((ext_vector_type(2)));
-constexpr int R = 4, NSTEP = SEQ / 16;
-constexpr int RAW = 0, QDT = R * 16384, KIT = QDT + 4096, KE = KIT + 4096, DEC = KE + 4096, SSQ = DEC + 512, LDS_BYTES = SSQ + 1024;
-constexpr float L2E = 1.4426950408889634f;
+#ifndef SCAN_STAGGER
+#define SCAN_STAGGER 1
+#endif
+constexpr int R = 8, NSTEP = SEQ / 16;
+constexpr int RAW = 0, PRD = R * 16384, PRD_SZ = 3 * 4096 + 512, QDT = 0, KIT = 4096, KE = 8192, DEC = 12288, SSQ = PRD + 2 * PRD_SZ, LDS_BYTES = SSQ + 1024;
 __device__ __forceinline__ s16x4 trd(LAS const unsigned char* p) { return __builtin_bit_cast(s16x4, __builtin_amdgcn_ds_read_tr16_b64_v4i16((LAS s16x4*)p)); }
 __device__ __forceinline__ s16x4 pk4(float a, float b, float c, float d) { u32x2 w; w.x = pk2(a, b); w.y = pk2(c, d); return __builtin_bit_cast(s16x4, w); }
 __device__ __forceinline__ bf16x8 cat8(s16x4 a, s16x4 b) { return __builtin_shufflevector(a, b, 0, 1, 2, 3, 4, 5, 6, 7); }
@@ -335,14 +359,14 @@
 __device__ __forceinline__ void scan_unit(LAS unsigned char* lds, const bf16* __restrict__ P, const float* __restrict__ onw, bf16* __restrict__ Y, int bh) {
     const int tid = threadIdx.x, wid = __builtin_amdgcn_readfirstlane(tid >> 6), lane = tid & 63, n = lane & 15, g = lane >> 4, tq = n >> 2, tp = n & 3;
     const int b = bh / NH, h = bh % NH;
-    const bf16* base = P + (size_t)b * SEQ * LDP + h * HD;
+    const bf16* base = P + (size_t)(b * NH + h) * SEQ * HD;
     size_t goff[2]; int ldst[2];
 #pragma unroll
     for (int ii = 0; ii < 2; ++ii) { const int i = 2 * wid + ii, ti = i >> 2, rg = i & 3, row = 4 * rg + (lane >> 4), pc = lane & 15, c = pc ^ ((row & 7) << 1);
         const int sec = (ti == 0) ? 1 : ((ti == 1) ? 0 : ti);
-        goff[ii] = (size_t)row * LDP + (size_t)sec * DI + c * 8; ldst[ii] = ti * 4096 + rg * 1024; }
+        goff[ii] = (size_t)row * HD + (size_t)sec * ((size_t)NB * NH * SEQ * HD) + c * 8; ldst[ii] = ti * 4096 + rg * 1024; }
 #define SC_DMA(step) do { const int st_ = (step) < NSTEP ? (step) : NSTEP - 1; const int sl_ = ((step) & (R - 1)) * 16384; _Pragma("unroll") for (int ii = 0; ii < 2; ++ii) \
-        __builtin_amdgcn_global_load_lds((const unsigned*)(base + (size_t)st_ * 16 * LDP + goff[ii]), (LAS unsigned*)(lds + RAW + sl_ + ldst[ii]), 16, 0, 0); } while (0)
+        __builtin_amdgcn_global_load_lds((const unsigned*)(base + (size_t)st_ * 16 * HD + goff[ii]), (LAS unsigned*)(lds + RAW + sl_ + ldst[ii]), 16, 0, 0); } while (0)
     const int rrow = 4 * g + tq;
     const int rtr = rrow * 256 + ((2 * wid + (tp >> 1)) ^ ((rrow & 7) << 1)) * 16 + 8 * (tp & 1);
     const int rsg = n * 256 + ((2 * wid + (g >> 1)) ^ ((n & 7) << 1)) * 16 + 8 * (g & 1);
@@ -352,72 +376,78 @@
     const int rke = (g >> 1) * 2048 + n * 16 + (g & 1) * 8;
     const int rdec = (4 * g) * 4;
     s16x4 ltri; { short one = (short)0x3F80; ltri[0] = (4 * g + 0 <= n) ? one : (short)0; ltri[1] = (4 * g + 1 <= n) ? one : (short)0; ltri[2] = (4 * g + 2 <= n) ? one : (short)0; ltri[3] = (4 * g + 3 <= n) ? one : (short)0; }
-    const f32x4 gain = *(const f32x4*)(onw + h * HD + 16 * wid + 4 * g);
+    f32x4 gain = *(const f32x4*)(onw + h * HD + 16 * wid + 4 * g);
+    asm volatile("" : "+v"(gain[0]), "+v"(gain[1]), "+v"(gain[2]), "+v"(gain[3]));
     f32x4 S[8];
 #pragma unroll
     for (int t = 0; t < 8; ++t) S[t] = (f32x4){0.f, 0.f, 0.f, 0.f};
     f32x4 oprev = (f32x4){0.f, 0.f, 0.f, 0.f};
-    SC_DMA(0); SC_DMA(1); SC_DMA(2);
-    for (int st = 0; st <= NSTEP; ++st) {
-        if (st < 3) asm volatile("s_waitcnt vmcnt(4) lgkmcnt(0)" ::: "memory"); else asm volatile("s_waitcnt vmcnt(6) lgkmcnt(0)" ::: "memory");
+#define SC_PREP(s_) do { const LAS unsigned char* raw_ = lds + RAW + ((s_) & (R - 1)) * 16384; LAS unsigned char* img_ = lds + PRD + ((s_) & 1) * PRD_SZ; \
+        const s16x4 lfB = trd(raw_ + rtr), qsB = trd(raw_ + 4096 + rtr); \
+        const f32x4 G = __builtin_amdgcn_mfma_f32_16x16x16bf16_1k(ltri, lfB, (f32x4){0.f, 0.f, 0.f, 0.f}, 0, 0, 0); \
+        const float dec_ = __builtin_amdgcn_exp2f(__shfl(G[3], 48 + n)); \
+        float qd[4], ki[4], ke[4]; \
+        _Pragma("unroll") for (int j = 0; j < 4; ++j) { const float lf = bf2f((unsigned short)lfB[j]), qs = bf2f((unsigned short)qsB[j]); \
+            const float E = __builtin_amdgcn_exp2f(G[j]), Ei = __builtin_amdgcn_exp2f(-G[j]); \
+            const float kk = 1.0f - __builtin_amdgcn_exp2f(lf); \
+            qd[j] = qs * E; ki[j] = kk * Ei; ke[j] = ki[j] * dec_; } \
+        *(LAS s16x4*)(img_ + QDT + wq) = pk4(qd[0], qd[1], qd[2], qd[3]); \
+        *(LAS s16x4*)(img_ + KIT + wq) = pk4(ki[0], ki[1], ki[2], ki[3]); \
+        *(LAS s16x4*)(img_ + KE + wk) = pk4(ke[0], ke[1], ke[2], ke[3]); \
+        if (g == 0) *(LAS float*)(img_ + DEC + (16 * wid + n) * 4) = dec_; } while (0)
+#define SC_OUT(s_) do { const LAS unsigned char* rawp = lds + RAW + ((s_) & (R - 1)) * 16384; const LAS unsigned char* sq = lds + SSQ + ((s_) & 1) * 512 + n * 32; \
+        const f32x4 a = *(const LAS f32x4*)sq, c = *(const LAS f32x4*)(sq + 16); \
+        const float tot = ((a[0] + a[1]) + (a[2] + a[3])) + ((c[0] + c[1]) + (c[2] + c[3])); \
+        const float rs = __builtin_amdgcn_rsqf(tot * (1.0f / HD) + EPS); \
+        const s16x4 sgv = *(const LAS s16x4*)(rawp + 3 * 4096 + rsg); \
+        const float y0 = oprev[0] * rs * gain[0] * bf2f((unsigned short)sgv[0]), y1 = oprev[1] * rs * gain[1] * bf2f((unsigned short)sgv[1]); \
+        const float y2 = oprev[2] * rs * gain[2] * bf2f((unsigned short)sgv[2]), y3 = oprev[3] * rs * gain[3] * bf2f((unsigned short)sgv[3]); \
+        u32x2 w; w.x = pk2(y0, y1); w.y = pk2(y2, y3); \
+        *(u32x2*)(Y + (size_t)(b * SEQ + 16 * (s_) + n) * DI + h * HD + 16 * wid + 4 * g) = w; } while (0)
+    SC_DMA(0); SC_DMA(1); SC_DMA(2); SC_DMA(3); SC_DMA(4); SC_DMA(5);
+    asm volatile("s_waitcnt vmcnt(10)" ::: "memory");
+    SC_BAR();
+    SC_PREP(0);
+    for (int st = 0; st < NSTEP; ++st) {
+        if (st < 6) asm volatile("s_waitcnt vmcnt(8) lgkmcnt(0)" ::: "memory"); else asm volatile("s_waitcnt vmcnt(12) lgkmcnt(0)" ::: "memory");
         SC_BAR();
-        const LAS unsigned char* raw = lds + RAW + (st & (R - 1)) * 16384;
-        if (st < NSTEP) {
-            const s16x4 lfB = trd(raw + rtr), qsB = trd(raw + 4096 + rtr);
-            f32x4 G = __builtin_amdgcn_mfma_f32_16x16x16bf16_1k(ltri, lfB, (f32x4){0.f, 0.f, 0.f, 0.f}, 0, 0, 0);
-            const float Glast = __shfl(G[3], 48 + n);
-            float qd[4], ki[4], ke[4];
-#pragma unroll
-            for (int j = 0; j < 4; ++j) { const float lf = bf2f((unsigned short)lfB[j]), qs = bf2f((unsigned short)qsB[j]);
-                const float E = __builtin_amdgcn_exp2f(G[j] * L2E), Ei = __builtin_amdgcn_exp2f(-G[j] * L2E), Ee = __builtin_amdgcn_exp2f((Glast - G[j]) * L2E);
-                const float kk = 1.0f - __builtin_amdgcn_exp2f(lf * L2E);
-                qd[j] = qs * E; ki[j] = kk * Ei; ke[j] = kk * Ee; }
-            *(LAS s16x4*)(lds + QDT + wq) = pk4(qd[0], qd[1], qd[2], qd[3]);
-            *(LAS s16x4*)(lds + KIT + wq) = pk4(ki[0], ki[1], ki[2], ki[3]);
-            *(LAS s16x4*)(lds + KE + wk) = pk4(ke[0], ke[1], ke[2], ke[3]);
-            if (g == 0) *(LAS float*)(lds + DEC + (16 * wid + n) * 4) = __builtin_amdgcn_exp2f(Glast * L2E);
+        SC_DMA(st + 6);
+        if (SCAN_STAGGER && wid >= 4 && st + 1 < NSTEP) SC_PREP(st + 1);
+        if (st > 0) SC_OUT(st - 1);
+        {
+            const LAS unsigned char* raw = lds + RAW + (st & (R - 1)) * 16384; const LAS unsigned char* img = lds + PRD + (st & 1) * PRD_SZ;
+            s16x4 qf[8], kf[8];
+#pragma unroll
+            for (int t = 0; t < 8; ++t) { qf[t] = trd(img + QDT + rqt + 512 * t); kf[t] = trd(img + KIT + rqt + 512 * t); }
+            const s16x4 vf = trd(raw + 2 * 4096 + rtr);
+            f32x4 sc = (f32x4){0.f, 0.f, 0.f, 0.f};
+#pragma unroll
+            for (int u = 0; u < 4; ++u) sc = __builtin_amdgcn_mfma_f32_16x16x32_bf16(cat8(kf[2 * u], kf[2 * u + 1]), cat8(qf[2 * u], qf[2 * u + 1]), sc, 0, 0, 0);
+#pragma unroll
+            for (int j = 0; j < 4; ++j) sc[j] = (4 * g + j <= n) ? sc[j] : 0.f;
+            f32x4 o = (f32x4){0.f, 0.f, 0.f, 0.f};
+#pragma unroll
+            for (int u = 0; u < 4; ++u) { const s16x4 s0 = pk4(S[2 * u][0], S[2 * u][1], S[2 * u][2], S[2 * u][3]), s1 = pk4(S[2 * u + 1][0], S[2 * u + 1][1], S[2 * u + 1][2], S[2 * u + 1][3]);
+                o = __builtin_amdgcn_mfma_f32_16x16x32_bf16(cat8(s0, s1), cat8(qf[2 * u], qf[2 * u + 1]), o, 0, 0, 0); }
+            o = __builtin_amdgcn_mfma_f32_16x16x16bf16_1k(vf, pk4(sc[0], sc[1], sc[2], sc[3]), o, 0, 0, 0);
+#pragma unroll
+            for (int t = 0; t < 8; ++t) { const s16x4 kef = *(const LAS s16x4*)(img + KE + rke + 256 * t); const f32x4 dv = *(const LAS f32x4*)(img + DEC + rdec + 64 * t);
+                S[t] = __builtin_amdgcn_mfma_f32_16x16x16bf16_1k(kef, vf, S[t] * dv, 0, 0, 0); }
+            float ss = (o[0] * o[0] + o[1] * o[1]) + (o[2] * o[2] + o[3] * o[3]);
+            ss += __shfl_xor(ss, 16); ss += __shfl_xor(ss, 32);
+            if (g == 0) *(LAS float*)(lds + SSQ + (st & 1) * 512 + (n * 8 + wid) * 4) = ss;
+            oprev = o;
         }
-        if (st > 0) {
-            const LAS unsigned char* rawp = lds + RAW + ((st - 1) & (R - 1)) * 16384;
-            const LAS unsigned char* sq = lds + SSQ + ((st - 1) & 1) * 512 + n * 32;
-            const f32x4 a = *(const LAS f32x4*)sq, c = *(const LAS f32x4*)(sq + 16);
-            const float tot = ((a[0] + a[1]) + (a[2] + a[3])) + ((c[0] + c[1]) + (c[2] + c[3]));
-            const float rs = 1.0f / sqrtf(tot * (1.0f / HD) + EPS);
-            const s16x4 sgv = *(const LAS s16x4*)(rawp + 3 * 4096 + rsg);
-            const float y0 = oprev[0] * rs * gain[0] * bf2f((unsigned short)sgv[0]), y1 = oprev[1] * rs * gain[1] * bf2f((unsigned short)sgv[1]);
-            const float y2 = oprev[2] * rs * gain[2] * bf2f((unsigned short)sgv[2]), y3 = oprev[3] * rs * gain[3] * bf2f((unsigned short)sgv[3]);
-            u32x2 w; w.x = pk2(y0, y1); w.y = pk2(y2, y3);
-            *(u32x2*)(Y + (size_t)(b * SEQ + 16 * (st - 1) + n) * DI + h * HD + 16 * wid + 4 * g) = w;
-        }
-        if (st == NSTEP) break;
-        asm volatile("s_waitcnt lgkmcnt(0)" ::: "memory");
-        SC_BAR();
-        SC_DMA(st + 3);
-        s16x4 qf[8], kf[8];
-#pragma unroll
-        for (int t = 0; t < 8; ++t) { qf[t] = trd(lds + QDT + rqt + 512 * t); kf[t] = trd(lds + KIT + rqt + 512 * t); }
-        const s16x4 vf = trd(raw + 2 * 4096 + rtr);
-        f32x4 sc = (f32x4){0.f, 0.f, 0.f, 0.f};
-#pragma unroll
-        for (int u = 0; u < 4; ++u) sc = __builtin_amdgcn_mfma_f32_16x16x32_bf16(cat8(kf[2 * u], kf[2 * u + 1]), cat8(qf[2 * u], qf[2 * u + 1]), sc, 0, 0, 0);
-#pragma unroll
-        for (int j = 0; j < 4; ++j) sc[j] = (4 * g + j <= n) ? sc[j] : 0.f;
-        f32x4 o = (f32x4){0.f, 0.f, 0.f, 0.f};
-#pragma unroll
-        for (int u = 0; u < 4; ++u) { const s16x4 s0 = pk4(S[2 * u][0], S[2 * u][1], S[2 * u][2], S[2 * u][3]), s1 = pk4(S[2 * u + 1][0], S[2 * u + 1][1], S[2 * u + 1][2], S[2 * u + 1][3]);
-            o = __builtin_amdgcn_mfma_f32_16x16x32_bf16(cat8(s0, s1), cat8(qf[2 * u], qf[2 * u + 1]), o, 0, 0, 0); }
-        o = __builtin_amdgcn_mfma_f32_16x16x16bf16_1k(vf, pk4(sc[0], sc[1], sc[2], sc[3]), o, 0, 0, 0);
-#pragma unroll
-        for (int t = 0; t < 8; ++t) { const s16x4 kef = *(const LAS s16x4*)(lds + KE + rke + 256 * t); const f32x4 dv = *(const LAS f32x4*)(lds + DEC + rdec + 64 * t);
-            S[t] = __builtin_amdgcn_mfma_f32_16x16x16bf16_1k(kef, vf, S[t] * dv, 0, 0, 0); }
-        float ss = (o[0] * o[0] + o[1] * o[1]) + (o[2] * o[2] + o[3] * o[3]);
-        ss += __shfl_xor(ss, 16); ss += __shfl_xor(ss, 32);
-        if (g == 0) *(LAS float*)(lds + SSQ + (st & 1) * 512 + (n * 8 + wid) * 4) = ss;
-        oprev = o;
-    }
+        if ((!SCAN_STAGGER || wid < 4) && st + 1 < NSTEP) SC_PREP(st + 1);
+    }
+    asm volatile("s_waitcnt lgkmcnt(0)" ::: "memory");
+    SC_BAR();
+    SC_OUT(NSTEP - 1);
     asm volatile("s_waitcnt vmcnt(0) lgkmcnt(0)" ::: "memory");
     SC_BAR();
 #undef SC_DMA
+#undef SC_PREP
+#undef SC_OUT
 }
 #undef SC_BAR
 }
@@ -425,7 +455,8 @@
 namespace fox {
 enum { ORDER_NATURAL = 0, ORDER_REVERSED = 1, ORDER_PAIRED = 2, ORDER_XCD = 4 };
 constexpr int B = NB, H = NH, HKV = NH, SQ = SEQ, SKV = SEQ, D = HD, QOFF = 0, WINDOW = SEQ;
-constexpr int LDQ = LDP, LDO = DI;
+constexpr int LDQ = HD, LDO = DI;
+constexpr size_t SECSZ = (size_t)NB * NH * SEQ * HD;
 constexpr float THR = 8.f;
 constexpr int ORDER = ORDER_PAIRED | ORDER_XCD;
 constexpr bool WSKIP = false;
@@ -700,8 +731,8 @@
     const int qb = pass ? it.qb1 : it.qb0, kvh = it.bh / (nh / nhkv);
     BlockRef<TIn, TOut> r;
     const int b_ = it.bh / nh, h_ = it.bh % nh; (void)kvh; (void)K; (void)V;
-    const TIn* rowb = Q + (size_t)b_ * sq * LDQ + h_ * D;
-    r.Q = rowb + (size_t)qb * QB * LDQ; r.K = rowb + DI; r.V = rowb + 2 * DI; r.G = r.Q + 3 * DI;
+    const TIn* rowb = Q + (size_t)(b_ * nh + h_) * sq * LDQ;
+    r.Q = rowb + (size_t)qb * QB * LDQ; r.K = rowb + SECSZ; r.V = rowb + 2 * SECSZ; r.G = r.Q + 3 * SECSZ;
     r.O = O + ((size_t)b_ * sq + (size_t)qb * QB) * LDO + h_ * D; r.P0 = qoff + qb * QB;
     return r;
 }
@@ -863,29 +894,40 @@
     const int lo = args.ph_lo, hi = args.ph_hi;
 #define IN(k) (lo <= (k) && (k) < hi)
 #define SEAM(k) do { if (IN(k) && IN((k) + 1)) xcd_barrier(bar); } while (0)
-
-    if (IN(0)) { prologue_phase(L, x, norm_w, w_in_a, w_out_a, w_in_b, w_out_b, ws, bx, G, wave, lane); }
+#ifndef REPEAT_PHASE
+#define REPEAT_PHASE (-1)
+#endif
+#define RUN(k, ...) do { if (IN(k)) { __VA_ARGS__ if (REPEAT_PHASE == (k)) { xcd_barrier(bar); __VA_ARGS__ } } } while (0)
+#ifdef PROBE_NULL_GEMM1
+#define PROBE_EXTRA() do { xcd_barrier(bar); pg8::Gemm g{HB, WA, M, LDP, D, 0}; pg8::StaticOrder S; S.init(M, LDP, G, bx); pg8::EpiNull E{0, 0}; pg8::gemm_phase<pg8::EpiNull, pg8::StaticOrder, true, true>(L, g, S, E); } while (0)
+#else
+#define PROBE_EXTRA() do { } while (0)
+#endif
+
+    RUN(0, { prologue_phase(L, 0, x, norm_w, w_in_a, w_out_a, w_in_b, w_out_b, ws, bx, G, wave, lane); } );
     SEAM(0);
-    if (IN(1)) { pg8::Gemm g{HB, WA, M, LDP, D, 0}; pg8::StaticOrder S; S.init(M, LDP, G, bx); pg8::EpiAct<0> E{P, lb_logits, LDP, 0};
-        pg8::gemm_phase<pg8::EpiAct<0>, pg8::StaticOrder, true, true>(L, g, S, E); }
+    RUN(1, { pg8::Gemm g{HB, WA, M, LDP, D, 0}; pg8::StaticOrder S; S.init(M, LDP, G, bx); pg8::EpiAct<0> E{P, lb_logits, LDP, 0};
+        pg8::gemm_phase<pg8::EpiAct<0>, pg8::StaticOrder, true, true>(L, g, S, E); } );
+    if (IN(1)) PROBE_EXTRA();
     SEAM(1);
-    if (IN(2)) { for (int bh = bx; bh < NB * NH; bh += G) scan::scan_unit(L, P, o_norm_a, Y, bh); }
+    RUN(2, { if (G >= 2 * NB * NH) { if (bx < NB * NH) scan::scan_unit(L, P, o_norm_a, Y, bx); else prologue_phase(L, 1, x, norm_w, w_in_a, w_out_a, w_in_b, w_out_b, ws, bx - NB * NH, G - NB * NH, wave, lane); }
+              else { for (int bh = bx; bh < NB * NH; bh += G) scan::scan_unit(L, P, o_norm_a, Y, bh); prologue_phase(L, 1, x, norm_w, w_in_a, w_out_a, w_in_b, w_out_b, ws, bx, G, wave, lane); } } );
     SEAM(2);
-    if (IN(3)) { pg8::Gemm g{Y, WOA, M, D, DI, 0}; pg8::StaticOrder S; S.init(M, D, G, bx); pg8::EpiRes E{x, X1, D, 0};
-        pg8::gemm_phase<pg8::EpiRes, pg8::StaticOrder, true, true>(L, g, S, E); }
+    RUN(3, { pg8::Gemm g{Y, WOA, M, D, DI, 0}; pg8::StaticOrder S; S.init(M, D, G, bx); pg8::EpiRes E{x, X1, D, 0};
+        pg8::gemm_phase<pg8::EpiRes, pg8::StaticOrder, true, true>(L, g, S, E); } );
     SEAM(3);
-    if (IN(4)) { const int gw = bx * 8 + wave, NGW = G * 8; for (int m = gw; m < M; m += NGW) rms_row_bf16(X1 + (size_t)m * D, norm_w + D, HB + (size_t)m * D, lane); }
+    RUN(4, { const int gw = bx * 8 + wave, NGW = G * 8; for (int m = gw; m < M; m += NGW) rms_row_bf16(X1 + (size_t)m * D, norm_w + D, HB + (size_t)m * D, lane); } );
     SEAM(4);
-    if (IN(5)) { flogit_phase(HB, WF, b_f, LS, bx, G);
+    RUN(5, { flogit_phase(HB, WF, b_f, LS, bx, G);
         pg8::Gemm g{HB, WB, M, LDP, D, 0}; pg8::StaticOrder S; S.init(M, LDP, G, bx); pg8::EpiAct<1> E{P, nullptr, LDP, 0};
-        pg8::gemm_phase<pg8::EpiAct<1>, pg8::StaticOrder, true, true>(L, g, S, E); }
+        pg8::gemm_phase<pg8::EpiAct<1>, pg8::StaticOrder, true, true>(L, g, S, E); } );
     SEAM(5);
-    if (IN(6)) { fox::attn_phase((char*)lds, P, LS, Y, bx, G); }
+    RUN(6, { fox::attn_phase((char*)lds, P, LS, Y, bx, G); } );
     SEAM(6);
-    if (IN(7)) { pg8::Gemm g{Y, WOB, M, D, DI, 0}; pg8::StaticOrder S; S.init(M, D, G, bx); pg8::EpiRes E{X1, out, D, 0};
-        pg8::gemm_phase<pg8::EpiRes, pg8::StaticOrder, true, true>(L, g, S, E); }
+    RUN(7, { pg8::Gemm g{Y, WOB, M, D, DI, 0}; pg8::StaticOrder S; S.init(M, D, G, bx); pg8::EpiRes E{X1, out, D, 0};
+        pg8::gemm_phase<pg8::EpiRes, pg8::StaticOrder, true, true>(L, g, S, E); } );
     SEAM(7);
-    if (IN(8)) { const int gw = bx * 8 + wave, NGW = G * 8; for (int m = gw; m < M; m += NGW) rms_row_f32(out + (size_t)m * D, final_norm, out + (size_t)m * D, lane); }
+    RUN(8, { const int gw = bx * 8 + wave, NGW = G * 8; for (int m = gw; m < M; m += NGW) rms_row_f32(out + (size_t)m * D, final_norm, out + (size_t)m * D, lane); } );
 #undef IN
 #undef SEAM
 }
```

Result: faster. 5.947 ms (-3.2%).
